# Kernel tuning notes

Hardware: AMD Instinct MI355X
Metric: run time of the kernel (lower is better)

The kernel has to match this reference:

```python
"""Two-layer chunk-causal hybrid encoder trunk.

Even layers: one combined input projection feeding two parallel head groups,
  (A) chunked gMLP spatial gating (4 groups, 128-position blocks, block-lower-triangular
      chunk mask) and (B) Conformer convolution module (GLU -> causal depthwise conv(31)
      -> LayerNorm -> swish). Outputs are concatenated into one output projection.
Odd layers: S5-style block-diagonal complex state-space layer (groups of 16 channels,
  64-dim complex diagonal state per group, ZOH, associative scan) -> GELU -> GLU output
  projection.
Every layer then cross-attends (4 heads) into the memory tokens and runs a SwiGLU FFN.
Pre-RMSNorm on every sub-layer, plain residual adds, final RMSNorm.

Inputs:  x (BATCH, SEQ, D_MODEL), mem (BATCH, MEM_LEN, D_MODEL), plus parameters.
Output:  (BATCH, SEQ, D_MODEL).
"""
import math
import jax, jax.numpy as jnp
from jax import lax

D_MODEL = 1024
BATCH = 8
SEQ = 4096
DEPTH = 2

CHUNK = 64
MEM_LEN = 256
EPS = 1e-6
A_WIDTH = 512
A_GROUPS = 4
A_GROUP_DIM = A_WIDTH // A_GROUPS
GMLP_BLOCK = 128
B_WIDTH = 512
CONV_WIDTH = 31
MIX_WIDTH = A_WIDTH + B_WIDTH
IN_WIDTH = 2 * A_WIDTH + 2 * B_WIDTH
C_WIDTH = 512
C_GROUP_CH = 16
C_GROUPS = C_WIDTH // C_GROUP_CH
C_STATE = 64
DT_MIN = 1e-3
DT_MAX = 1e-1
CA_HEADS = 4
CA_HEAD_DIM = D_MODEL // CA_HEADS
FFN_HIDDEN = -(-8 * D_MODEL // (3 * 256)) * 256
N_EVEN = (DEPTH + 1) // 2
N_ODD = DEPTH // 2


def rmsnorm(x, g):
    xf = x.astype(jnp.float32)
    y = xf * lax.rsqrt(jnp.mean(xf * xf, axis=-1, keepdims=True) + EPS)
    return (y * g.astype(jnp.float32)).astype(x.dtype)


def layernorm(x, g=None, b=None):
    xf = x.astype(jnp.float32)
    mu = jnp.mean(xf, axis=-1, keepdims=True)
    xc = xf - mu
    y = xc * lax.rsqrt(jnp.mean(xc * xc, axis=-1, keepdims=True) + EPS)
    if g is not None:
        y = y * g.astype(jnp.float32) + b.astype(jnp.float32)
    return y.astype(x.dtype)


def gmlp_spatial_gate(u, v, w_s, b_s):
    bn, s, _ = v.shape
    v = layernorm(v)
    v = v.reshape(bn, s // GMLP_BLOCK, GMLP_BLOCK, A_GROUPS, A_GROUP_DIM)
    chunk_id = jnp.arange(GMLP_BLOCK) // CHUNK
    mask = chunk_id[None, :] <= chunk_id[:, None]
    w = jnp.where(mask[None], w_s, jnp.zeros_like(w_s))
    sg = jnp.einsum('gij,bnjgc->bnigc', w, v) + b_s.T[None, None, :, :, None]
    return u * sg.reshape(bn, s, A_WIDTH)


def conformer_conv(a, g, conv_w, conv_b, ln_g, ln_b):
    h = a * jax.nn.sigmoid(g)
    h = lax.conv_general_dilated(
        h, conv_w[:, None, :].astype(h.dtype), window_strides=(1,),
        padding=[(CONV_WIDTH - 1, 0)], dimension_numbers=('NWC', 'WIO', 'NWC'),
        feature_group_count=B_WIDTH) + conv_b
    h = layernorm(h, ln_g, ln_b)
    return jax.nn.silu(h)


def _complex_affine_combine(e1, e2):
    a1r, a1i, b1r, b1i = e1
    a2r, a2i, b2r, b2i = e2
    ar = a1r * a2r - a1i * a2i
    ai = a1r * a2i + a1i * a2r
    br = a2r * b1r - a2i * b1i + b2r
    bi = a2r * b1i + a2i * b1r + b2i
    return (ar, ai, br, bi)


def s5_layer(u, lam_re, lam_im, log_dt, b_re, b_im, c_re, c_im, d_skip):
    bn, s, _ = u.shape
    f32 = jnp.float32
    uf = u.astype(f32)
    dt = jnp.exp(log_dt.astype(f32))[:, None]
    lr = lam_re.astype(f32)
    li = lam_im.astype(f32)
    mag = jnp.exp(lr * dt)
    ar = mag * jnp.cos(li * dt)
    ai = mag * jnp.sin(li * dt)
    den = lr * lr + li * li
    qr = ((ar - 1.0) * lr + ai * li) / den
    qi = (ai * lr - (ar - 1.0) * li) / den
    br_ = b_re.astype(f32)
    bi_ = b_im.astype(f32)
    bbr = qr[..., None] * br_ - qi[..., None] * bi_
    bbi = qr[..., None] * bi_ + qi[..., None] * br_
    ug = uf.reshape(bn, s, C_GROUPS, C_GROUP_CH).transpose(1, 0, 2, 3)
    bu_r = jnp.einsum('sbgc,gpc->sbgp', ug, bbr)
    bu_i = jnp.einsum('sbgc,gpc->sbgp', ug, bbi)
    a_r = jnp.broadcast_to(ar[None, None], (s, 1, C_GROUPS, C_STATE))
    a_i = jnp.broadcast_to(ai[None, None], (s, 1, C_GROUPS, C_STATE))
    _, _, xr, xi = lax.associative_scan(_complex_affine_combine, (a_r, a_i, bu_r, bu_i), axis=0)
    y = (jnp.einsum('sbgp,gcp->sbgc', xr, c_re.astype(f32))
         - jnp.einsum('sbgp,gcp->sbgc', xi, c_im.astype(f32)))
    y = y.transpose(1, 0, 2, 3).reshape(bn, s, C_WIDTH) + d_skip.astype(f32) * uf
    return y.astype(u.dtype)


def cross_attention(xn, memn, wq, wk, wv, wo):
    bn, s, _ = xn.shape
    m = memn.shape[1]
    q = (xn @ wq).reshape(bn, s, CA_HEADS, CA_HEAD_DIM)
    k = (memn @ wk).reshape(bn, m, CA_HEADS, CA_HEAD_DIM)
    v = (memn @ wv).reshape(bn, m, CA_HEADS, CA_HEAD_DIM)
    sc = jnp.einsum('bshd,bmhd->bhsm', q, k).astype(jnp.float32) * (CA_HEAD_DIM ** -0.5)
    p = jax.nn.softmax(sc, axis=-1).astype(v.dtype)
    o = jnp.einsum('bhsm,bmhd->bshd', p, v).reshape(bn, s, D_MODEL)
    return o @ wo


def swiglu(xn, wg, wu, wd):
    return (jax.nn.silu(xn @ wg) * (xn @ wu)) @ wd


def setup_inputs(seed: int = 0) -> dict:
    key = jax.random.key(seed)
    ks = iter(jax.random.split(key, 48))

    def nrm(shape, scale):
        return jax.random.normal(next(ks), shape, jnp.float32) * scale

    def gain(shape):
        return 1.0 + nrm(shape, 0.02)

    d, h = D_MODEL, FFN_HIDDEN
    inp = {}
    inp['x'] = nrm((BATCH, SEQ, d), 1.0)
    inp['mem'] = nrm((BATCH, MEM_LEN, d), 1.0)
    inp['e_norm'] = gain((N_EVEN, d))
    inp['e_w_in'] = nrm((N_EVEN, d, IN_WIDTH), d ** -0.5)
    inp['e_gmlp_w'] = nrm((N_EVEN, A_GROUPS, GMLP_BLOCK, GMLP_BLOCK), 0.5 * GMLP_BLOCK ** -0.5)
    inp['e_gmlp_b'] = gain((N_EVEN, A_GROUPS, GMLP_BLOCK))
    inp['e_conv_w'] = nrm((N_EVEN, CONV_WIDTH, B_WIDTH), CONV_WIDTH ** -0.5)
    inp['e_conv_b'] = nrm((N_EVEN, B_WIDTH), 0.02)
    inp['e_conv_ln_g'] = gain((N_EVEN, B_WIDTH))
    inp['e_conv_ln_b'] = nrm((N_EVEN, B_WIDTH), 0.02)
    inp['e_w_out'] = nrm((N_EVEN, MIX_WIDTH, d), MIX_WIDTH ** -0.5)
    inp['o_norm'] = gain((N_ODD, d))
    inp['o_w_in'] = nrm((N_ODD, d, C_WIDTH), d ** -0.5)
    inp['o_lam_re'] = -0.5 + nrm((N_ODD, C_GROUPS, C_STATE), 0.01)
    inp['o_lam_im'] = (math.pi * jnp.arange(C_STATE, dtype=jnp.float32))[None, None, :] + nrm((N_ODD, C_GROUPS, C_STATE), 0.01)
    inp['o_log_dt'] = jax.random.uniform(next(ks), (N_ODD, C_GROUPS), jnp.float32, math.log(DT_MIN), math.log(DT_MAX))
    inp['o_b_re'] = nrm((N_ODD, C_GROUPS, C_STATE, C_GROUP_CH), (2 * C_GROUP_CH) ** -0.5)
    inp['o_b_im'] = nrm((N_ODD, C_GROUPS, C_STATE, C_GROUP_CH), (2 * C_GROUP_CH) ** -0.5)
    inp['o_c_re'] = nrm((N_ODD, C_GROUPS, C_GROUP_CH, C_STATE), (2 * C_STATE) ** -0.5)
    inp['o_c_im'] = nrm((N_ODD, C_GROUPS, C_GROUP_CH, C_STATE), (2 * C_STATE) ** -0.5)
    inp['o_d'] = gain((N_ODD, C_WIDTH))
    inp['o_w_out'] = nrm((N_ODD, C_WIDTH, 2 * d), C_WIDTH ** -0.5)
    inp['ca_norm'] = gain((DEPTH, d))
    inp['ca_mem_norm'] = gain((DEPTH, d))
    inp['ca_wq'] = nrm((DEPTH, d, d), d ** -0.5)
    inp['ca_wk'] = nrm((DEPTH, d, d), d ** -0.5)
    inp['ca_wv'] = nrm((DEPTH, d, d), d ** -0.5)
    inp['ca_wo'] = nrm((DEPTH, d, d), d ** -0.5)
    inp['ffn_norm'] = gain((DEPTH, d))
    inp['ffn_w_gate'] = nrm((DEPTH, d, h), d ** -0.5)
    inp['ffn_w_up'] = nrm((DEPTH, d, h), d ** -0.5)
    inp['ffn_w_down'] = nrm((DEPTH, h, d), h ** -0.5)
    inp['final_norm'] = gain((d,))
    return inp


def reference(x, mem, e_norm, e_w_in, e_gmlp_w, e_gmlp_b, e_conv_w, e_conv_b, e_conv_ln_g,
              e_conv_ln_b, e_w_out, o_norm, o_w_in, o_lam_re, o_lam_im, o_log_dt, o_b_re,
              o_b_im, o_c_re, o_c_im, o_d, o_w_out, ca_norm, ca_mem_norm, ca_wq, ca_wk, ca_wv,
              ca_wo, ffn_norm, ffn_w_gate, ffn_w_up, ffn_w_down, final_norm):
    for i in range(DEPTH):
        j = i // 2
        if i % 2 == 0:
            hn = rmsnorm(x, e_norm[j])
            proj = hn @ e_w_in[j]
            a_u, a_v, b_a, b_g = jnp.split(proj, [A_WIDTH, 2 * A_WIDTH, 2 * A_WIDTH + B_WIDTH], axis=-1)
            out_a = gmlp_spatial_gate(jax.nn.gelu(a_u), jax.nn.gelu(a_v), e_gmlp_w[j], e_gmlp_b[j])
            out_b = conformer_conv(b_a, b_g, e_conv_w[j], e_conv_b[j], e_conv_ln_g[j], e_conv_ln_b[j])
            mix = jnp.concatenate([out_a, out_b], axis=-1) @ e_w_out[j]
        else:
            hn = rmsnorm(x, o_norm[j])
            u = hn @ o_w_in[j]
            y = s5_layer(u, o_lam_re[j], o_lam_im[j], o_log_dt[j], o_b_re[j], o_b_im[j],
                         o_c_re[j], o_c_im[j], o_d[j])
            o = jax.nn.gelu(y) @ o_w_out[j]
            mix = o[..., :D_MODEL] * jax.nn.sigmoid(o[..., D_MODEL:])
        x = x + mix
        x = x + cross_attention(rmsnorm(x, ca_norm[i]), rmsnorm(mem, ca_mem_norm[i]),
                                ca_wq[i], ca_wk[i], ca_wv[i], ca_wo[i])
        x = x + swiglu(rmsnorm(x, ffn_norm[i]), ffn_w_gate[i], ffn_w_up[i], ffn_w_down[i])
    return rmsnorm(x, final_norm)
```

## Files before the change

kernel.hip:

```cpp
#include <hip/hip_runtime.h>
#include <hip/hip_cooperative_groups.h>
#include <cstdio>
#include <cstdint>
namespace cg = cooperative_groups;

#ifndef MK_MULTI
#define MK_MULTI 0
#endif
#ifndef MK_ALIGN
#define MK_ALIGN true
#endif
#ifndef MK_CGSYNC
#define MK_CGSYNC 0
#endif

#define LAS __attribute__((address_space(3)))
typedef unsigned short bf16_t;
typedef short bf16x8 __attribute__((ext_vector_type(8)));
typedef float f32x4 __attribute__((ext_vector_type(4)));
typedef float f32x2 __attribute__((ext_vector_type(2)));
typedef unsigned u32x4 __attribute__((ext_vector_type(4)));
typedef unsigned u32x2 __attribute__((ext_vector_type(2)));

constexpr int T = 32768, D = 1024, SEQ = 4096, NB = 8, MT = 2048, FH = 2816;
constexpr float EPS = 1e-6f;
constexpr int SL = 32;
constexpr int NCH = T / SL;
constexpr int AK = SL * 16 + 128;

constexpr size_t MiB = 1u << 20;
constexpr size_t WS_WIN0 = 0, WS_WOUT0 = 4 * MiB, WS_WOIN = 6 * MiB, WS_WOOUT = 7 * MiB, WS_WQ = 9 * MiB, WS_WK = 13 * MiB, WS_WV = 17 * MiB, WS_WO = 21 * MiB;
constexpr size_t WS_WGU = 25 * MiB, WS_WD = 47 * MiB, WS_GW = 58 * MiB, WS_AL = 59 * MiB, WS_BT3 = 60 * MiB, WS_GM = 80 * MiB, WS_MEMN = 88 * MiB, WS_KL = 92 * MiB, WS_VT = 100 * MiB;
constexpr size_t WS_XB = 110 * MiB, WS_QO = 174 * MiB, WS_P = 238 * MiB, WS_R0 = 302 * MiB;
constexpr size_t WS_HM = WS_R0, WS_U = WS_R0, WS_V = WS_R0 + 32 * MiB, WS_H = WS_R0 + 64 * MiB, WS_MIX = WS_R0 + 96 * MiB;
constexpr size_t WS_ACOMB = WS_R0, WS_XLOC = WS_R0 + 40 * MiB, WS_Y = WS_R0 + 56 * MiB;
constexpr size_t WS_SS = WS_R0 + 176 * MiB, WS_VST = WS_SS + 2 * MiB, WS_BAR = WS_VST + 1 * MiB, WS_END = WS_BAR + 1 * MiB;
constexpr size_t WGU_L = (size_t)2 * FH * D * 2, WD_L = (size_t)D * FH * 2, WSQ_L = (size_t)D * D * 2;

constexpr int RING_BYTES = 131072, XCH_OFF = RING_BYTES, MISC_OFF = RING_BYTES + 8192, LDS_BYTES = 147456;

__device__ __forceinline__ unsigned cvt_pk_bf16(float lo, float hi) { unsigned r; asm volatile("v_cvt_pk_bf16_f32 %0, %1, %2" : "=v"(r) : "v"(lo), "v"(hi)); return r; }
__device__ __forceinline__ float bf2f(unsigned short b) { return __builtin_bit_cast(float, (unsigned)b << 16); }
__device__ __forceinline__ float bflo(unsigned w) { return __builtin_bit_cast(float, w << 16); }
__device__ __forceinline__ float bfhi(unsigned w) { return __builtin_bit_cast(float, w & 0xffff0000u); }
__device__ __forceinline__ float sigmoid_f(float x) { return __builtin_amdgcn_rcpf(1.0f + __expf(-x)); }
__device__ __forceinline__ float silu_f(float x) { return x * sigmoid_f(x); }
__device__ __forceinline__ float gelu_f(float x) { return x * sigmoid_f(1.5957691216f * (x + 0.044715f * x * x * x)); }
typedef unsigned long long u64;
__device__ __forceinline__ void fx_add(u64* p, float q) { atomicAdd(p, (u64)(long long)(q * 16777216.0f)); }
__device__ __forceinline__ float fx_get(const u64* p) { return (float)(long long)(*p) * (1.0f / 16777216.0f); }
__device__ __forceinline__ float wave_sum(float v) {
#pragma unroll
    for (int o = 1; o < 64; o <<= 1) v += __shfl_xor(v, o);
    return v;
}
__device__ __forceinline__ u32x4 pack8(f32x4 a, f32x4 b) { u32x4 w; w.x = cvt_pk_bf16(a[0], a[1]); w.y = cvt_pk_bf16(a[2], a[3]); w.z = cvt_pk_bf16(b[0], b[1]); w.w = cvt_pk_bf16(b[2], b[3]); return w; }

namespace pg8 {
constexpr int BM = 256, BK = 64, HALF = 128, HTB = HALF * BK * 2, NXCD = 8, WGM = 8;
__device__ __forceinline__ int lds_byte(int r, int c) { const int st = (r >> 4) * 2 + (c >> 5), rr = r & 15, cc = c & 31, ob = rr * 64 + cc * 2; return st * 1024 + (ob ^ (((ob >> 9) & 1) << 5)); }
__device__ __forceinline__ void stage_rc(int b, int& R, int& C) { const int st = b / 1024, sb = b % 1024, swz = sb ^ (((sb >> 9) & 1) << 5); R = (st >> 1) * 16 + swz / 64; C = (st & 1) * 32 + (swz % 64) / 2; }
__device__ __forceinline__ int perm32(int rho) { const int n = rho >> 4, i = rho & 15; return 8 * (i >> 2) + 4 * n + (i & 3); }

struct Unit { int pm, pn, z; };
struct Gemm { const bf16_t* A; const bf16_t* Bt; int lda, ldb, K, nz0; long sAz0, sAz1, sBz0, sBz1; };
struct Sched {
    int nM, nN, per, total, G, c;
    __device__ __forceinline__ void init(int nM_, int nN_, int nz, int G_, int c_) { nM = nM_; nN = nN_; per = nM_ * nN_; total = per * nz; G = G_; c = c_; }
    __device__ __forceinline__ bool next(int i, Unit& u) const {
        const long L = (long)i * G + c; if (L >= total) return false;
        const int z = (int)(L / per); int wgid = (int)(L % per);
        { const int q = per / NXCD, r = per % NXCD, xcd = wgid % NXCD, off = wgid / NXCD; wgid = (xcd < r ? xcd * (q + 1) : r * (q + 1) + (xcd - r) * q) + off; }
        const int nig = WGM * nN, gid = wgid / nig, fm = gid * WGM, gsz = (nM - fm) < WGM ? (nM - fm) : WGM;
        u.pm = fm + ((wgid % nig) % gsz); u.pn = (wgid % nig) / gsz; u.z = z; return true;
    }
};

template <bool ALIGN, class Epi>
__device__ __forceinline__ void gemm_phase(LAS unsigned char* lds, const Gemm g, const Sched& S, const Epi& E, const int tid) {
    const int wid = __builtin_amdgcn_readfirstlane(tid >> 6), lane = tid & 63, wr = wid >> 2, wc = wid & 3, fr = lane & 15, fq = lane >> 4;
    const int nt = g.K / BK;
    unsigned voffA[2], voffB[2];
#pragma unroll
    for (int i = 0; i < 2; ++i) { int R, C; stage_rc(tid * 16 + i * 8192, R, C); const int Rb = (R & ~31) + perm32(R & 31);
        voffA[i] = (unsigned)(R * g.lda + C) * 2u; voffB[i] = (unsigned)(Rb * g.ldb + C) * 2u; }
    const size_t kstep = (size_t)(BK * 2);
    const size_t hsA = (size_t)HALF * g.lda * 2, hsB = (size_t)HALF * g.ldb * 2;
    const unsigned ldsw = (unsigned)wid * 1024u;
    const int aoff = lds_byte(wr * 64 + fr, fq * 8), boff = lds_byte(wc * 32 + fr, fq * 8);
#define PG8_SA(b, h) (((b) * 2 + (h)) * HTB)
#define PG8_SB(b, h) ((4 + (b) * 2 + (h)) * HTB)
#define PG8_STAGE(bufoff, gbase, voff) do { _Pragma("unroll") for (int _i = 0; _i < 2; ++_i) \
        __builtin_amdgcn_global_load_lds((const unsigned*)((const char*)(gbase) + (voff)[_i]), (LAS unsigned*)(lds + (bufoff) + ldsw + _i * 8192), 16, 0, 0); } while (0)
#define PG8_LDA(dst, b, h) do { _Pragma("unroll") for (int m = 0; m < 4; ++m) _Pragma("unroll") for (int k = 0; k < 2; ++k) dst[m][k] = *(const LAS bf16x8*)(lds + PG8_SA(b, h) + aoff + m * 2048 + k * 1024); } while (0)
#define PG8_LDB(dst, b, h) do { _Pragma("unroll") for (int n = 0; n < 2; ++n) _Pragma("unroll") for (int k = 0; k < 2; ++k) dst[n][k] = *(const LAS bf16x8*)(lds + PG8_SB(b, h) + boff + n * 2048 + k * 1024); } while (0)
#define PG8_MMA(ai, bj, At, Bt) do { __builtin_amdgcn_s_setprio(1); _Pragma("unroll") for (int m = 0; m < 4; ++m) _Pragma("unroll") for (int n = 0; n < 2; ++n) _Pragma("unroll") for (int k = 0; k < 2; ++k) \
        acc[ai][bj][m][n] = __builtin_amdgcn_mfma_f32_16x16x32_bf16(Bt[n][k], At[m][k], acc[ai][bj][m][n], 0, 0, 0); __builtin_amdgcn_s_setprio(0); } while (0)
#define PG8_WAIT_V(n) asm volatile("s_waitcnt vmcnt(" #n ")" ::: "memory")
#define PG8_WAIT_L(n) asm volatile("s_waitcnt lgkmcnt(" #n ")" ::: "memory")
#define PG8_BAR __builtin_amdgcn_s_barrier()
#define PG8_SCHED __builtin_amdgcn_sched_barrier(0)
#define PG8_UA(u) ((const char*)g.A + 2 * ((size_t)((u).z % g.nz0) * g.sAz0 + (size_t)((u).z / g.nz0) * g.sAz1 + (size_t)(u).pm * BM * g.lda))
#define PG8_UB(u) ((const char*)g.Bt + 2 * ((size_t)((u).z % g.nz0) * g.sBz0 + (size_t)((u).z / g.nz0) * g.sBz1 + (size_t)(u).pn * BM * g.ldb))
    Unit cur, nxt; int ui = 0;
    if (!S.next(0, cur)) return;
    f32x4 acc[2][2][4][2];
#pragma unroll
    for (int a = 0; a < 2; ++a)
#pragma unroll
        for (int b = 0; b < 2; ++b)
#pragma unroll
            for (int m = 0; m < 4; ++m)
#pragma unroll
                for (int n = 0; n < 2; ++n) acc[a][b][m][n] = (f32x4){0.f, 0.f, 0.f, 0.f};
    bf16x8 At[4][2], B0[2][2], B1[2][2];
    const char* cA = PG8_UA(cur); const char* cB = PG8_UB(cur);
    PG8_STAGE(PG8_SB(0, 0), cB, voffB); PG8_STAGE(PG8_SB(0, 1), cB + hsB, voffB); PG8_STAGE(PG8_SA(0, 0), cA, voffA); PG8_STAGE(PG8_SA(0, 1), cA + hsA, voffA);
    if (wr == 1) PG8_BAR;
    PG8_WAIT_V(2); PG8_BAR;
    PG8_STAGE(PG8_SB(1, 0), cB + kstep, voffB); PG8_STAGE(PG8_SA(1, 0), cA + kstep, voffA); PG8_STAGE(PG8_SB(1, 1), cB + hsB + kstep, voffB);
    PG8_WAIT_V(6); PG8_BAR;
    for (;;) {
        const bool has_next = S.next(ui + 1, nxt);
        const char* nA = has_next ? PG8_UA(nxt) : cA; const char* nB = has_next ? PG8_UB(nxt) : cB;
        for (int t = 0; t < nt; t += 2) {
            const bool last = (t == nt - 2);
            const char* a1 = cA + (size_t)(t + 1) * kstep;
            const char* a2 = last ? nA : cA + (size_t)(t + 2) * kstep; const char* b2 = last ? nB : cB + (size_t)(t + 2) * kstep;
            const char* a3 = a2 + kstep; const char* b3 = b2 + kstep;
            PG8_LDB(B0, 0, 0); PG8_LDB(B1, 0, 1); PG8_SCHED; PG8_LDA(At, 0, 0); PG8_STAGE(PG8_SA(1, 1), a1 + hsA, voffA);
            PG8_WAIT_V(8); PG8_WAIT_L(0); PG8_BAR; PG8_MMA(0, 0, At, B0); PG8_MMA(0, 1, At, B1); PG8_BAR; PG8_SCHED;
            PG8_LDA(At, 0, 1); PG8_STAGE(PG8_SB(0, 0), b2, voffB); PG8_STAGE(PG8_SB(0, 1), b2 + hsB, voffB); PG8_STAGE(PG8_SA(0, 0), a2, voffA);
            PG8_WAIT_V(8); PG8_WAIT_L(0); PG8_BAR; PG8_MMA(1, 0, At, B0); PG8_MMA(1, 1, At, B1); PG8_BAR; PG8_SCHED;
            PG8_LDB(B0, 1, 0); PG8_LDB(B1, 1, 1); PG8_SCHED; PG8_LDA(At, 1, 0); PG8_STAGE(PG8_SA(0, 1), a2 + hsA, voffA);
            PG8_WAIT_V(8); PG8_WAIT_L(0); PG8_BAR; PG8_MMA(0, 0, At, B0); PG8_MMA(0, 1, At, B1); PG8_BAR; PG8_SCHED;
            PG8_LDA(At, 1, 1); PG8_STAGE(PG8_SB(1, 0), b3, voffB); PG8_STAGE(PG8_SB(1, 1), b3 + hsB, voffB); PG8_STAGE(PG8_SA(1, 0), a3, voffA);
            PG8_WAIT_V(8); PG8_WAIT_L(0); PG8_BAR; PG8_MMA(1, 0, At, B0); PG8_MMA(1, 1, At, B1); PG8_BAR; PG8_SCHED;
        }
        if (ALIGN) { if (wr == 0) PG8_BAR; }
        E(acc, cur, wr, wc, fr, fq, lds);
        if (!has_next) break;
#pragma unroll
        for (int a = 0; a < 2; ++a)
#pragma unroll
            for (int b = 0; b < 2; ++b)
#pragma unroll
                for (int m = 0; m < 4; ++m)
#pragma unroll
                    for (int n = 0; n < 2; ++n) acc[a][b][m][n] = (f32x4){0.f, 0.f, 0.f, 0.f};
        cur = nxt; cA = nA; cB = nB; ++ui;
        if (ALIGN) { if (wr == 1) PG8_BAR; }
    }
    PG8_WAIT_V(0);
    if (!ALIGN) { if (wr == 0) PG8_BAR; }
    PG8_BAR;
#undef PG8_SA
#undef PG8_SB
#undef PG8_STAGE
#undef PG8_LDA
#undef PG8_LDB
#undef PG8_MMA
#undef PG8_UA
#undef PG8_UB
}

typedef f32x4 Acc[2][2][4][2];
#define EPI_ARGS Acc& acc, const Unit& u, int wr, int wc, int fr, int fq, LAS unsigned char* lds
__device__ __forceinline__ int efence() { asm volatile("" ::: "memory"); return 1; }
#define ROWLOOP _Pragma("unroll") for (int ai = 0; ai < 2; ++ai) _Pragma("unroll") for (int m = 0; m < 4; ++m) for (int once_ = efence(); once_; once_ = 0)

struct EpiIn0 {
    const u64* ss; bf16_t* U; bf16_t* V; bf16_t* H; u64* vst;
    __device__ __forceinline__ void operator()(EPI_ARGS) const {
        const int row0 = u.pm * 256 + wr * 64 + fr;
        if (u.pn < 4) {
            bf16_t* dst = (u.pn < 2) ? U : V; const int col0 = (u.pn & 1) * 256 + wc * 32 + 8 * fq; const bool st = u.pn >= 2;
            ROWLOOP { const int row = row0 + ai * 128 + m * 16; const float rs = rsqrtf(fx_get(ss + row) * (1.0f / D) + EPS); float s = 0.f, q = 0.f;
#pragma unroll
                for (int bj = 0; bj < 2; ++bj) { f32x4 v0 = acc[ai][bj][m][0] * rs, v1 = acc[ai][bj][m][1] * rs;
#pragma unroll
                    for (int e = 0; e < 4; ++e) { v0[e] = gelu_f(v0[e]); v1[e] = gelu_f(v1[e]); s += v0[e] + v1[e]; q += v0[e] * v0[e] + v1[e] * v1[e]; }
                    *(u32x4*)(dst + (size_t)row * 512 + col0 + bj * 128) = pack8(v0, v1); }
                if (st) { s += __shfl_xor(s, 16); s += __shfl_xor(s, 32); q += __shfl_xor(q, 16); q += __shfl_xor(q, 32);
                    if (fq == 0) { fx_add(vst + 2 * row, s); fx_add(vst + 2 * row + 1, q); } }
            }
        } else {
            const int col0 = (u.pn - 4) * 128 + wc * 32 + 8 * fq;
            ROWLOOP { const int row = row0 + ai * 128 + m * 16; const float rs = rsqrtf(fx_get(ss + row) * (1.0f / D) + EPS); f32x4 h0, h1;
#pragma unroll
                for (int e = 0; e < 4; ++e) { h0[e] = acc[ai][0][m][0][e] * rs * sigmoid_f(acc[ai][1][m][0][e] * rs); h1[e] = acc[ai][0][m][1][e] * rs * sigmoid_f(acc[ai][1][m][1][e] * rs); }
                *(u32x4*)(H + (size_t)row * 512 + col0) = pack8(h0, h1); }
        }
    }
};
__device__ __forceinline__ void unpack8(u32x4 b, f32x4& o0, f32x4& o1) { o0 = (f32x4){bflo(b.x), bfhi(b.x), bflo(b.y), bfhi(b.y)}; o1 = (f32x4){bflo(b.z), bfhi(b.z), bflo(b.w), bfhi(b.w)}; }
template <bool GLU> struct EpiRes {
    bf16_t* xb; u64* ss;
    __device__ __forceinline__ void operator()(EPI_ARGS) const {
        const int row0 = u.pm * 256 + wr * 64 + fr;
        ROWLOOP { const int row = row0 + ai * 128 + m * 16; float q = 0.f;
            if (GLU) { const size_t off = (size_t)row * D + u.pn * 128 + wc * 32 + 8 * fq;
                f32x4 o0, o1; unpack8(*(const u32x4*)(xb + off), o0, o1);
#pragma unroll
                for (int e = 0; e < 4; ++e) { o0[e] += acc[ai][0][m][0][e] * sigmoid_f(acc[ai][1][m][0][e]); o1[e] += acc[ai][0][m][1][e] * sigmoid_f(acc[ai][1][m][1][e]);
                    q += o0[e] * o0[e] + o1[e] * o1[e]; }
                *(u32x4*)(xb + off) = pack8(o0, o1);
            } else {
#pragma unroll
                for (int bj = 0; bj < 2; ++bj) { const size_t off = (size_t)row * D + u.pn * 256 + bj * 128 + wc * 32 + 8 * fq;
                    f32x4 o0, o1; unpack8(*(const u32x4*)(xb + off), o0, o1); o0 += acc[ai][bj][m][0]; o1 += acc[ai][bj][m][1];
#pragma unroll
                    for (int e = 0; e < 4; ++e) q += o0[e] * o0[e] + o1[e] * o1[e];
                    *(u32x4*)(xb + off) = pack8(o0, o1); }
            }
            q += __shfl_xor(q, 16); q += __shfl_xor(q, 32);
            if (fq == 0) fx_add(ss + row, q);
        }
    }
};
struct EpiStore {
    bf16_t* O; int ldc, nz0; long sz0, sz1; const u64* ss; float scale;
    __device__ __forceinline__ void operator()(EPI_ARGS) const {
        bf16_t* base = O + (size_t)(u.z % nz0) * sz0 + (size_t)(u.z / nz0) * sz1; const int row0 = u.pm * 256 + wr * 64 + fr, col0 = u.pn * 256 + wc * 32 + 8 * fq;
        ROWLOOP { const int row = row0 + ai * 128 + m * 16; const float rs = ss ? rsqrtf(fx_get(ss + row) * (1.0f / D) + EPS) * scale : scale;
#pragma unroll
            for (int bj = 0; bj < 2; ++bj) *(u32x4*)(base + (size_t)row * ldc + col0 + bj * 128) = pack8(acc[ai][bj][m][0] * rs, acc[ai][bj][m][1] * rs); }
    }
};
struct EpiSoftmax {
    bf16_t* P;
    __device__ __forceinline__ void operator()(EPI_ARGS) const {
        LAS float* X = (LAS float*)(lds + XCH_OFF); LAS float* Y = X + 1024;
        ROWLOOP { const int r = ai * 128 + wr * 64 + m * 16 + fr; float mx = -3.0e38f;
#pragma unroll
            for (int bj = 0; bj < 2; ++bj)
#pragma unroll
                for (int n = 0; n < 2; ++n)
#pragma unroll
                    for (int e = 0; e < 4; ++e) mx = fmaxf(mx, acc[ai][bj][m][n][e]);
            mx = fmaxf(mx, __shfl_xor(mx, 16)); mx = fmaxf(mx, __shfl_xor(mx, 32));
            if (fq == 0) X[r * 4 + wc] = mx; }
        asm volatile("s_waitcnt lgkmcnt(0)" ::: "memory"); __builtin_amdgcn_s_barrier(); asm volatile("" ::: "memory");
        ROWLOOP { const int r = ai * 128 + wr * 64 + m * 16 + fr; const f32x4 xm = *(const LAS f32x4*)(X + r * 4); const float mx = fmaxf(fmaxf(xm[0], xm[1]), fmaxf(xm[2], xm[3])); float s = 0.f;
#pragma unroll
            for (int bj = 0; bj < 2; ++bj)
#pragma unroll
                for (int n = 0; n < 2; ++n)
#pragma unroll
                    for (int e = 0; e < 4; ++e) { const float p = __expf(acc[ai][bj][m][n][e] - mx); acc[ai][bj][m][n][e] = p; s += p; }
            s += __shfl_xor(s, 16); s += __shfl_xor(s, 32);
            if (fq == 0) Y[r * 4 + wc] = s; }
        asm volatile("s_waitcnt lgkmcnt(0)" ::: "memory"); __builtin_amdgcn_s_barrier(); asm volatile("" ::: "memory");
        bf16_t* base = P + (size_t)u.z * SEQ * 256;
        ROWLOOP { const int r = ai * 128 + wr * 64 + m * 16 + fr; const f32x4 ys = *(const LAS f32x4*)(Y + r * 4); const float inv = 1.0f / ((ys[0] + ys[1]) + (ys[2] + ys[3]));
#pragma unroll
            for (int bj = 0; bj < 2; ++bj) *(u32x4*)(base + (size_t)(u.pm * 256 + r) * 256 + bj * 128 + wc * 32 + 8 * fq) = pack8(acc[ai][bj][m][0] * inv, acc[ai][bj][m][1] * inv); }
    }
};
struct EpiFfn1 {
    const u64* ss; bf16_t* HM;
    __device__ __forceinline__ void operator()(EPI_ARGS) const {
        const int row0 = u.pm * 256 + wr * 64 + fr, col0 = u.pn * 128 + wc * 32 + 8 * fq;
        ROWLOOP { const int row = row0 + ai * 128 + m * 16; const float rs = rsqrtf(fx_get(ss + row) * (1.0f / D) + EPS); f32x4 h0, h1;
#pragma unroll
            for (int e = 0; e < 4; ++e) { h0[e] = silu_f(acc[ai][0][m][0][e] * rs) * (acc[ai][1][m][0][e] * rs); h1[e] = silu_f(acc[ai][0][m][1][e] * rs) * (acc[ai][1][m][1][e] * rs); }
            *(u32x4*)(HM + (size_t)row * FH + col0) = pack8(h0, h1); }
    }
};
struct EpiOin {
    const u64* ss; bf16_t* AC;
    __device__ __forceinline__ void operator()(EPI_ARGS) const {
        const int row0 = u.pm * 256 + wr * 64 + fr;
        ROWLOOP { const int row = row0 + ai * 128 + m * 16; const float rs = rsqrtf(fx_get(ss + row) * (1.0f / D) + EPS);
#pragma unroll
            for (int bj = 0; bj < 2; ++bj) { const int col = u.pn * 256 + bj * 128 + wc * 32 + 8 * fq;
                *(u32x4*)(AC + (size_t)(col >> 4) * NCH * AK + (size_t)(row / SL) * AK + (row % SL) * 16 + (col & 8)) = pack8(acc[ai][bj][m][0] * rs, acc[ai][bj][m][1] * rs); } }
    }
};
struct EpiS5State {
    float* XL;
    __device__ __forceinline__ void operator()(EPI_ARGS) const {
        const int row0 = u.pm * 256 + wr * 64 + fr, col0 = wc * 32 + 8 * fq;
        ROWLOOP { const int row = row0 + ai * 128 + m * 16; float* p = XL + (size_t)u.z * NCH * 128 + (size_t)row * 128 + col0;
            *(f32x4*)p = acc[ai][0][m][0]; *(f32x4*)(p + 4) = acc[ai][0][m][1]; }
    }
};
struct EpiS5Out {
    const bf16_t* AC; const float* dsk; bf16_t* Y;
    __device__ __forceinline__ void operator()(EPI_ARGS) const {
        const int g = u.z, row0 = u.pm * 256 + wr * 64 + fr;
        ROWLOOP { const int row = row0 + ai * 128 + m * 16;
#pragma unroll
            for (int bj = 0; bj < 2; ++bj) { const int col = u.pn * 256 + bj * 128 + wc * 32 + 8 * fq, k = col >> 4, ch = g * 16 + (col & 8);
                const u32x4 uu = *(const u32x4*)(AC + (size_t)g * NCH * AK + (size_t)row * AK + col);
                const f32x4 d0 = *(const f32x4*)(dsk + ch), d1 = *(const f32x4*)(dsk + ch + 4);
                f32x4 y0 = acc[ai][bj][m][0], y1 = acc[ai][bj][m][1];
                y0[0] += d0[0] * bflo(uu.x); y0[1] += d0[1] * bfhi(uu.x); y0[2] += d0[2] * bflo(uu.y); y0[3] += d0[3] * bfhi(uu.y);
                y1[0] += d1[0] * bflo(uu.z); y1[1] += d1[1] * bfhi(uu.z); y1[2] += d1[2] * bflo(uu.w); y1[3] += d1[3] * bfhi(uu.w);
#pragma unroll
                for (int e = 0; e < 4; ++e) { y0[e] = gelu_f(y0[e]); y1[e] = gelu_f(y1[e]); }
                *(u32x4*)(Y + (size_t)(row * SL + k) * 512 + ch) = pack8(y0, y1); } }
    }
};
}

#define XB_TMO      128
#define XB_XCNT(j)  (256  + 64 * (j))
#define XB_XSUB(j)  (1280 + 64 * (j))
#define XB_XGEN(j)  (2304 + 64 * (j))
#define XB_TOP      3328
#define XB_TOPGEN   3392
#define XCD_BAR_WORDS 3456
#define XB_SPIN_CAP (1u << 22)
__device__ __forceinline__ unsigned xb_ld(unsigned* p)              { return __hip_atomic_load(p, __ATOMIC_RELAXED, __HIP_MEMORY_SCOPE_AGENT); }
__device__ __forceinline__ unsigned xb_add(unsigned* p, unsigned v) { return __hip_atomic_fetch_add(p, v, __ATOMIC_RELAXED, __HIP_MEMORY_SCOPE_AGENT); }
__device__ __forceinline__ unsigned xb_xcc_id() { return (unsigned)__builtin_amdgcn_s_getreg((3 << 11) | 20) & 0xFu; }
#define XB_SPIN(cond, bar) do { unsigned _sp = 0; while (cond) { __builtin_amdgcn_s_sleep(1); \
    if ((++_sp & 255u) == 0u) { if (xb_ld(&(bar)[XB_TMO])) break; if (_sp > XB_SPIN_CAP) { atomicAdd(&(bar)[XB_TMO], 1u); break; } } } } while (0)
struct XcdBarrier { unsigned* bar; unsigned x; volatile LAS unsigned* st; };
__device__ __forceinline__ XcdBarrier xcd_barrier_post(unsigned* bar, volatile LAS unsigned* st) {
    XcdBarrier b; b.bar = bar; b.x = xb_xcc_id(); b.st = st;
    if (threadIdx.x == 0) (void)xb_add(&bar[XB_XCNT(b.x)], 1u);
    return b;
}
__device__ __forceinline__ void xcd_barrier_complete(unsigned* bar, unsigned x, unsigned& nloc, unsigned& nx) {
    const unsigned G = gridDim.x * gridDim.y * gridDim.z;
    unsigned sum, cnt, mine, sp = 0u;
    for (;;) {
        sum = 0u; cnt = 0u; mine = 0u;
#pragma unroll
        for (unsigned j = 0; j < 16; ++j) { const unsigned c = xb_ld(&bar[XB_XCNT(j)]); sum += c; cnt += (c > 0u) ? 1u : 0u; mine = (j == x) ? c : mine; }
        if (sum == G) break;
        __builtin_amdgcn_s_sleep(1);
        if ((++sp & 255u) == 0u) { if (xb_ld(&bar[XB_TMO])) break; if (sp > XB_SPIN_CAP) { atomicAdd(&bar[XB_TMO], 1u); break; } }
    }
    nloc = mine > 0u ? mine : 1u; nx = cnt > 0u ? cnt : 1u;
}
__device__ __forceinline__ void xcd_barrier(const XcdBarrier& b) {
    asm volatile("s_waitcnt vmcnt(0)" ::: "memory");
    __syncthreads();
    if (threadIdx.x == 0) {
        unsigned* bar = b.bar;
        __builtin_amdgcn_s_waitcnt(0);
        unsigned nloc = b.st[0], nx = b.st[1];
        if (nloc == 0u) { xcd_barrier_complete(bar, b.x, nloc, nx); b.st[0] = nloc; b.st[1] = nx; }
        const unsigned old = xb_add(&bar[XB_XSUB(b.x)], 1u);
        const unsigned gen = old / nloc;
        if (old + 1u == (gen + 1u) * nloc) {
            __builtin_amdgcn_fence(__ATOMIC_RELEASE, "agent");
            asm volatile("s_waitcnt vmcnt(0)" ::: "memory");
            const unsigned og = xb_add(&bar[XB_TOP], 1u);
            const unsigned tg = og / nx;
            if (og + 1u == (tg + 1u) * nx) xb_add(&bar[XB_TOPGEN], 1u);
            else XB_SPIN(xb_ld(&bar[XB_TOPGEN]) == tg, bar);
            __builtin_amdgcn_fence(__ATOMIC_ACQUIRE, "agent");
            xb_add(&bar[XB_XGEN(b.x)], 1u);
            asm volatile("s_waitcnt vmcnt(0)" ::: "memory");
        } else {
            XB_SPIN(xb_ld(&bar[XB_XGEN(b.x)]) == gen, bar);
            __builtin_amdgcn_fence(__ATOMIC_ACQUIRE, "agent");
            asm volatile("s_waitcnt vmcnt(0)" ::: "memory");
        }
    }
    __syncthreads();
}

struct ConvP { const float* W; bf16_t* WT; const float* gain; int K, ldn, cs, nblk, mode, roff, r; };
__device__ __forceinline__ void conv_load(const ConvP& p, float (&v)[32], int lane) {
    const int kb = p.r / p.nblk, nb = p.r % p.nblk; const float* src = p.W + (size_t)(64 * kb + (lane >> 5)) * p.ldn + p.cs + 32 * nb + (lane & 31);
#pragma unroll
    for (int i = 0; i < 32; ++i) v[i] = src[(size_t)(2 * i) * p.ldn];
}
__device__ __forceinline__ void conv_store(const ConvP& p, const float (&v)[32], LAS float* scr, int lane) {
    const int kb = p.r / p.nblk, nb = p.r % p.nblk, k0 = 64 * kb, c0 = 32 * nb, c = lane & 7;
    f32x4 g0 = {1.f, 1.f, 1.f, 1.f}, g1 = g0;
    if (p.gain) { g0 = *(const f32x4*)(p.gain + k0 + 8 * c); g1 = *(const f32x4*)(p.gain + k0 + 8 * c + 4); }
#pragma unroll
    for (int i = 0; i < 32; ++i) scr[(2 * i + (lane >> 5)) * 33 + (lane & 31)] = v[i];
    asm volatile("s_waitcnt lgkmcnt(0)" ::: "memory");
    const int drow = p.roff + (p.mode == 0 ? c0 : ((c0 >> 7) * 256 + (p.mode - 1) * 128 + (c0 & 127)));
#pragma unroll
    for (int j = 0; j < 4; ++j) { const int n = (lane >> 3) + 8 * j; const LAS float* s = scr + (8 * c) * 33 + n;
        u32x4 o; o.x = cvt_pk_bf16(s[0 * 33] * g0[0], s[1 * 33] * g0[1]); o.y = cvt_pk_bf16(s[2 * 33] * g0[2], s[3 * 33] * g0[3]); o.z = cvt_pk_bf16(s[4 * 33] * g1[0], s[5 * 33] * g1[1]); o.w = cvt_pk_bf16(s[6 * 33] * g1[2], s[7 * 33] * g1[3]);
        *(u32x4*)(p.WT + (size_t)(drow + n) * p.K + k0 + 8 * c) = o; }
    asm volatile("s_waitcnt lgkmcnt(0)" ::: "memory");
}
template <bool NORM, int R> __device__ __forceinline__ void rows_to_bf16(const float* x0, bf16_t* o0, u64* ssq, int lane) {
    f32x4 v[R][4]; float s[R];
#pragma unroll
    for (int r = 0; r < R; ++r) { const f32x4* xr = (const f32x4*)(x0 + (size_t)r * D) + lane;
#pragma unroll
        for (int j = 0; j < 4; ++j) v[r][j] = xr[64 * j]; }
#pragma unroll
    for (int r = 0; r < R; ++r) { float a = 0.f;
#pragma unroll
        for (int j = 0; j < 4; ++j) a += (v[r][j][0] * v[r][j][0] + v[r][j][1] * v[r][j][1]) + (v[r][j][2] * v[r][j][2] + v[r][j][3] * v[r][j][3]);
        s[r] = wave_sum(a); }
#pragma unroll
    for (int r = 0; r < R; ++r) { const float rs = NORM ? rsqrtf(s[r] * (1.0f / D) + EPS) : 1.0f; u32x2* o = (u32x2*)(o0 + (size_t)r * D) + lane;
#pragma unroll
        for (int j = 0; j < 4; ++j) { u32x2 w; w.x = cvt_pk_bf16(v[r][j][0] * rs, v[r][j][1] * rs); w.y = cvt_pk_bf16(v[r][j][2] * rs, v[r][j][3] * rs); o[64 * j] = w; }
        if (ssq && lane == 0) ssq[r] = (u64)(long long)(s[r] * 16777216.0f); }
}
__device__ __forceinline__ void cis_f(float ang, float& c, float& s) {
    float rev = ang * 0.15915494309189535f; rev = rev - rintf(rev);
    const float x = rev * 6.283185307179586f;
    const float h = x * 0.25f, h2 = h * h;
    float sh = h * (1.0f + h2 * (-1.6666667e-1f + h2 * (8.3333333e-3f + h2 * (-1.9841270e-4f + h2 * 2.7557319e-6f))));
    float ch = 1.0f + h2 * (-0.5f + h2 * (4.1666667e-2f + h2 * (-1.3888889e-3f + h2 * (2.4801587e-5f + h2 * -2.7557319e-7f))));
    float s2 = 2.f * sh * ch, c2 = 1.f - 2.f * sh * sh;
    s = 2.f * s2 * c2; c = 1.f - 2.f * s2 * s2;
}
__device__ __forceinline__ void s5_setup(int g, LAS unsigned char* lds, const float* lam_re, const float* lam_im, const float* log_dt, const float* b_re, const float* b_im, const float* c_re, const float* c_im,
                                         bf16_t* BT3, bf16_t* GM, float* AL, int tid) {
    LAS float* pwr = (LAS float*)lds; LAS float* pwi = pwr + 33 * 64; LAS float* Bbr = pwi + 33 * 64; LAS float* Bbi = Bbr + 1024; LAS float* Cr = Bbi + 1024; LAS float* Ci = Cr + 1024; LAS float* Kd = Ci + 1024;
    const float dt = __expf(log_dt[g]);
    for (int idx = tid; idx < 33 * 64; idx += 512) { const int d = idx >> 6, p = idx & 63; const float lr = lam_re[g * 64 + p], li = lam_im[g * 64 + p];
        const float mag = __expf(lr * dt * (float)d); float c, s; cis_f(li * dt * (float)d, c, s); pwr[idx] = mag * c; pwi[idx] = mag * s; }
    for (int idx = tid; idx < 1024; idx += 512) { const int p = idx >> 4; const float lr = lam_re[g * 64 + p], li = lam_im[g * 64 + p];
        const float mag = __expf(lr * dt); float c, s; cis_f(li * dt, c, s); const float ar = mag * c, ai = mag * s, den = lr * lr + li * li;
        const float qr = ((ar - 1.0f) * lr + ai * li) / den, qi = (ai * lr - (ar - 1.0f) * li) / den;
        const float br = b_re[g * 1024 + idx], bi = b_im[g * 1024 + idx];
        Bbr[idx] = qr * br - qi * bi; Bbi[idx] = qr * bi + qi * br;
        Cr[idx] = c_re[g * 1024 + idx]; Ci[idx] = c_im[g * 1024 + idx]; }
    __syncthreads();
    for (int idx = tid; idx < 32 * 256; idx += 512) { const int d = idx >> 8, co = (idx >> 4) & 15, ci = idx & 15; float a = 0.f;
        for (int p = 0; p < 64; ++p) { const float cr = Cr[co * 64 + p], cim = Ci[co * 64 + p], pr = pwr[d * 64 + p], pi = pwi[d * 64 + p];
            const float tr = cr * pr - cim * pi, ti = cr * pi + cim * pr; a += tr * Bbr[p * 16 + ci] - ti * Bbi[p * 16 + ci]; }
        Kd[idx] = a; }
    __syncthreads();
    bf16_t* bt = BT3 + (size_t)g * 512 * AK;
    for (int idx = tid; idx < 512 * (AK / 8); idx += 512) { const int n = idx / (AK / 8), q = idx % (AK / 8), kk0 = q * 8, k = n >> 4, co = n & 15; float v[8];
        if (kk0 < 512) { const int j = kk0 >> 4, ci0 = kk0 & 15;
#pragma unroll
            for (int e = 0; e < 8; ++e) v[e] = (j <= k) ? Kd[(k - j) * 256 + co * 16 + ci0 + e] : 0.f;
        } else { const int p0 = kk0 - 512;
#pragma unroll
            for (int e = 0; e < 8; ++e) { const int p = (p0 & 63) + e; const float cr = Cr[co * 64 + p], cim = Ci[co * 64 + p], pr = pwr[(k + 1) * 64 + p], pi = pwi[(k + 1) * 64 + p];
                v[e] = (p0 < 64) ? (cr * pr - cim * pi) : -(cr * pi + cim * pr); } }
        u32x4 w; w.x = cvt_pk_bf16(v[0], v[1]); w.y = cvt_pk_bf16(v[2], v[3]); w.z = cvt_pk_bf16(v[4], v[5]); w.w = cvt_pk_bf16(v[6], v[7]);
        *(u32x4*)(bt + (size_t)n * AK + kk0) = w; }
    bf16_t* gm = GM + (size_t)g * 256 * 512;
    for (int idx = tid; idx < 256 * 64; idx += 512) { const int n = idx >> 6, q = idx & 63, kk0 = q * 8; float v[8];
        if (n < 128) { const int p = n & 63, j = kk0 >> 4, ci0 = kk0 & 15; const float pr = pwr[(SL - 1 - j) * 64 + p], pi = pwi[(SL - 1 - j) * 64 + p];
#pragma unroll
            for (int e = 0; e < 8; ++e) { const float br = Bbr[p * 16 + ci0 + e], bi = Bbi[p * 16 + ci0 + e]; v[e] = (n < 64) ? (pr * br - pi * bi) : (pr * bi + pi * br); }
        } else {
#pragma unroll
            for (int e = 0; e < 8; ++e) v[e] = 0.f; }
        u32x4 w; w.x = cvt_pk_bf16(v[0], v[1]); w.y = cvt_pk_bf16(v[2], v[3]); w.z = cvt_pk_bf16(v[4], v[5]); w.w = cvt_pk_bf16(v[6], v[7]);
        *(u32x4*)(gm + (size_t)n * 512 + kk0) = w; }
    if (tid < 64) { AL[(g * 64 + tid) * 2] = pwr[SL * 64 + tid]; AL[(g * 64 + tid) * 2 + 1] = pwi[SL * 64 + tid]; }
    __syncthreads();
}

__device__ __forceinline__ void gmlp_unit(int unit, LAS unsigned char* lds, const bf16_t* U, const bf16_t* V, const u64* vst, const bf16_t* GW, const float* gb, bf16_t* MIX, int tid) {
    const int g = unit & 3, t0 = (unit >> 2) * 128, lane = tid & 63, wid = tid >> 6;
    LAS bf16_t* vT = (LAS bf16_t*)lds;
#pragma unroll
    for (int e = 0; e < 4; ++e) { const int q = tid + 512 * e, j = q >> 4, c8 = (q & 15) * 8;
        const u32x4 raw = *(const u32x4*)(V + (size_t)(t0 + j) * 512 + g * 128 + c8);
        const float s = fx_get(vst + 2 * (t0 + j)), ss = fx_get(vst + 2 * (t0 + j) + 1), mean = s * (1.0f / 512.0f), var = ss * (1.0f / 512.0f) - mean * mean, rstd = rsqrtf(fmaxf(var, 0.f) + EPS);
        float v[8] = {bflo(raw.x), bfhi(raw.x), bflo(raw.y), bfhi(raw.y), bflo(raw.z), bfhi(raw.z), bflo(raw.w), bfhi(raw.w)};
#pragma unroll
        for (int i = 0; i < 8; i += 2) { const unsigned pk = cvt_pk_bf16((v[i] - mean) * rstd, (v[i + 1] - mean) * rstd); vT[(c8 + i) * 136 + j] = (bf16_t)(pk & 0xffffu); vT[(c8 + i + 1) * 136 + j] = (bf16_t)(pk >> 16); } }
    __syncthreads();
    const int il = lane & 15, kq = lane >> 4, i = wid * 16 + il;
    bf16x8 wf[4];
#pragma unroll
    for (int ks = 0; ks < 4; ++ks) wf[ks] = *(const bf16x8*)(GW + (size_t)g * 16384 + (size_t)i * 128 + ks * 32 + kq * 8);
    const float bias = gb[g * 128 + i];
#pragma unroll 2
    for (int nt = 0; nt < 8; ++nt) { f32x4 a = {0.f, 0.f, 0.f, 0.f};
#pragma unroll
        for (int ks = 0; ks < 4; ++ks) { const bf16x8 vf = *(const LAS bf16x8*)(vT + (nt * 16 + il) * 136 + ks * 32 + kq * 8); a = __builtin_amdgcn_mfma_f32_16x16x32_bf16(vf, wf[ks], a, 0, 0, 0); }
        const size_t tok = (size_t)(t0 + i); const int c = g * 128 + nt * 16 + kq * 4;
        const u32x2 uu = *(const u32x2*)(U + tok * 512 + c);
        u32x2 o; o.x = cvt_pk_bf16(bflo(uu.x) * (a[0] + bias), bfhi(uu.x) * (a[1] + bias)); o.y = cvt_pk_bf16(bflo(uu.y) * (a[2] + bias), bfhi(uu.y) * (a[3] + bias));
        *(u32x2*)(MIX + tok * 1024 + c) = o; }
    __syncthreads();
}
__device__ __forceinline__ void conv_unit(int unit, LAS unsigned char* lds, const bf16_t* H, const float* cw, const float* cb, const float* lng, const float* lnb, bf16_t* MIX, int tid) {
    const int t0 = unit * 32, s0 = t0 % SEQ, lane = tid & 63, wid = tid >> 6;
    LAS bf16_t* hin = (LAS bf16_t*)lds;
    LAS float* cout = (LAS float*)(lds + 62 * 1024);
    for (int q = tid; q < 62 * 64; q += 512) { const int r = q >> 6, c8 = (q & 63) * 8; u32x4 v = {0u, 0u, 0u, 0u};
        if (s0 - 30 + r >= 0) v = *(const u32x4*)(H + (size_t)(t0 - 30 + r) * 512 + c8);
        *(LAS u32x4*)(hin + r * 512 + c8) = v; }
    float w[31];
#pragma unroll
    for (int k = 0; k < 31; ++k) w[k] = cw[k * 512 + tid];
    const float bias = cb[tid];
    __syncthreads();
#pragma unroll 1
    for (int tg = 0; tg < 4; ++tg) { float x[38];
#pragma unroll
        for (int r = 0; r < 38; ++r) x[r] = bf2f(hin[(tg * 8 + r) * 512 + tid]);
#pragma unroll
        for (int o = 0; o < 8; ++o) { float a = bias;
#pragma unroll
            for (int k = 0; k < 31; ++k) a += w[k] * x[o + k];
            cout[(tg * 8 + o) * 516 + tid] = a; } }
    __syncthreads();
#pragma unroll 1
    for (int tt = 0; tt < 4; ++tt) { const int row = wid * 4 + tt; const f32x4 v0 = *(const LAS f32x4*)(cout + row * 516 + lane * 8), v1 = *(const LAS f32x4*)(cout + row * 516 + lane * 8 + 4);
        const float mean = wave_sum((v0[0] + v0[1]) + (v0[2] + v0[3]) + (v1[0] + v1[1]) + (v1[2] + v1[3])) * (1.0f / 512.0f);
        const f32x4 d0 = v0 - mean, d1 = v1 - mean;
        const float var = wave_sum((d0[0] * d0[0] + d0[1] * d0[1]) + (d0[2] * d0[2] + d0[3] * d0[3]) + (d1[0] * d1[0] + d1[1] * d1[1]) + (d1[2] * d1[2] + d1[3] * d1[3])) * (1.0f / 512.0f);
        const float rstd = rsqrtf(var + EPS);
        const f32x4 g0 = *(const f32x4*)(lng + lane * 8), g1 = *(const f32x4*)(lng + lane * 8 + 4), b0 = *(const f32x4*)(lnb + lane * 8), b1 = *(const f32x4*)(lnb + lane * 8 + 4);
        f32x4 y0 = d0 * rstd * g0 + b0, y1 = d1 * rstd * g1 + b1;
#pragma unroll
        for (int e = 0; e < 4; ++e) { y0[e] = silu_f(y0[e]); y1[e] = silu_f(y1[e]); }
        *(u32x4*)(MIX + (size_t)(t0 + row) * 1024 + 512 + lane * 8) = pack8(y0, y1); }
    __syncthreads();
}

struct Args { const float* in[33]; float* out; unsigned char* ws; int ph_lo, ph_hi; };
constexpr int NPHASE = 27;

typedef const __attribute__((address_space(4))) Args* KArgP;
__device__ __forceinline__ KArgP fresh_args() { KArgP p = (KArgP)__builtin_amdgcn_kernarg_segment_ptr(); asm volatile("" : "+s"(p)); return p; }

__global__ void __launch_bounds__(512, 2) trunk_fwd(Args args_unused) {
    extern __shared__ __attribute__((aligned(16))) unsigned char lds_raw[];
    LAS unsigned char* lds = (LAS unsigned char*)lds_raw;
    cg::grid_group grid = cg::this_grid();
    { volatile LAS unsigned* MISC0 = (volatile LAS unsigned*)(lds + MISC_OFF); if (threadIdx.x < 32) MISC0[threadIdx.x] = 0u; }
    __syncthreads();
    int lo, hi;
    { KArgP ap = fresh_args(); lo = ap->ph_lo; hi = ap->ph_hi; }
#if !MK_MULTI && !MK_CGSYNC
    { KArgP ap = fresh_args(); (void)xcd_barrier_post((unsigned*)(ap->ws + WS_BAR), (volatile LAS unsigned*)(lds + MISC_OFF) + 8); }
#endif
    int nsync = 0;
#if MK_MULTI
#define SEAM(k) do { } while (0)
#elif MK_CGSYNC
#define SEAM(k) do { if (rep_ + 1 == nrep_ && (k) + 1 < hi) grid.sync(); } while (0)
#else
#define SEAM(k) do { if (rep_ + 1 == nrep_ && (k) + 1 < hi) { if (hi > 1000) grid.sync(); else { KArgP ap_ = fresh_args(); XcdBarrier xb_; xb_.bar = (unsigned*)(ap_->ws + WS_BAR); xb_.x = xb_xcc_id(); xb_.st = (volatile LAS unsigned*)(lds + MISC_OFF) + 8; xcd_barrier(xb_); } ++nsync; } } while (0)
#endif
#ifndef ONLY
#define ONLY -1
#endif
#ifndef REPMASK
#define REPMASK 0
#endif
#define PHASE(id, k) if ((ONLY < 0 || ONLY == (id)) && lo <= (k) && (k) < hi) for (int rep_ = 0, nrep_ = (((REPMASK) >> (id)) & 1) ? 2 : 1; rep_ < nrep_; ++rep_)
    (void)nsync;
#define LOCALS KArgP ap = fresh_args(); unsigned char* ws = ap->ws; float* out = ap->out; const float* x_in = ap->in[0]; \
    int tid_ = threadIdx.x, G_ = gridDim.x, bx_ = blockIdx.x; asm volatile("" : "+v"(tid_), "+s"(G_), "+s"(bx_)); \
    const int tid = tid_, lane = tid & 63, wave = __builtin_amdgcn_readfirstlane(tid >> 6), G = G_, bx = bx_, gw = bx * 8 + wave, NGW = G * 8; \
    bf16_t* XB = (bf16_t*)(ws + WS_XB); u64* SS = (u64*)(ws + WS_SS); u64* VST = (u64*)(ws + WS_VST); bf16_t* QO = (bf16_t*)(ws + WS_QO); bf16_t* Pb = (bf16_t*)(ws + WS_P); \
    bf16_t* HM = (bf16_t*)(ws + WS_HM); bf16_t* MEMN = (bf16_t*)(ws + WS_MEMN); bf16_t* KL = (bf16_t*)(ws + WS_KL); bf16_t* VT = (bf16_t*)(ws + WS_VT); \
    bf16_t* U = (bf16_t*)(ws + WS_U); bf16_t* V = (bf16_t*)(ws + WS_V); bf16_t* H = (bf16_t*)(ws + WS_H); bf16_t* MIX = (bf16_t*)(ws + WS_MIX); \
    bf16_t* AC = (bf16_t*)(ws + WS_ACOMB); float* XL = (float*)(ws + WS_XLOC); bf16_t* Y = (bf16_t*)(ws + WS_Y); u64* SSa = SS + (size_t)(3 * l) * T; \
    (void)out; (void)x_in; (void)lane; (void)gw; (void)NGW; (void)XB; (void)VST; (void)QO; (void)Pb; (void)HM; (void)MEMN; (void)KL; (void)VT; (void)U; (void)V; (void)H; (void)MIX; (void)AC; (void)XL; (void)Y; (void)SSa; (void)wave;

    PHASE(0, 0) { const int l = 0; LOCALS
        { f32x4* z = (f32x4*)(SS + T); const int n4 = 7 * T * 2 / 4; for (int i = bx * 512 + tid; i < n4; i += G * 512) z[i] = (f32x4){0.f, 0.f, 0.f, 0.f};
          f32x4* z2 = (f32x4*)VST; const int m4 = 2 * T * 2 / 4; for (int i = bx * 512 + tid; i < m4; i += G * 512) z2[i] = (f32x4){0.f, 0.f, 0.f, 0.f}; }
        LAS float* scr = (LAS float*)(lds + wave * 16384);
#define CONVJOB(Wp, K_, ldn_, cs_, nc_, WTp, mode_, roff_, gain_) { const int nblk_ = (nc_) / 32, cnt_ = ((K_) / 64) * nblk_; \
            if (r >= 0 && r < cnt_) { cp.W = (Wp); cp.WT = (bf16_t*)(WTp); cp.gain = (gain_); cp.K = (K_); cp.ldn = (ldn_); cp.cs = (cs_); cp.nblk = nblk_; cp.mode = (mode_); cp.roff = (roff_); cp.r = r; } r -= cnt_; }
#define CONVLOOKUP(cp, it_) { int r = (it_); \
            CONVJOB(ap->in[3], 1024, 2048, 0, 1024, ws + WS_WIN0, 0, 0, ap->in[2]); \
            CONVJOB(ap->in[3], 1024, 2048, 1024, 512, ws + WS_WIN0, 1, 1024, ap->in[2]); \
            CONVJOB(ap->in[3], 1024, 2048, 1536, 512, ws + WS_WIN0, 2, 1024, ap->in[2]); \
            CONVJOB(ap->in[10], 1024, 1024, 0, 1024, ws + WS_WOUT0, 0, 0, nullptr); \
            CONVJOB(ap->in[12], 1024, 512, 0, 512, ws + WS_WOIN, 0, 0, ap->in[11]); \
            CONVJOB(ap->in[21], 512, 2048, 0, 1024, ws + WS_WOOUT, 1, 0, nullptr); \
            CONVJOB(ap->in[21], 512, 2048, 1024, 1024, ws + WS_WOOUT, 2, 0, nullptr); \
            _Pragma("unroll") for (int l2 = 0; l2 < 2; ++l2) { \
                CONVJOB(ap->in[24] + (size_t)l2 * D * D, 1024, 1024, 0, 1024, ws + WS_WQ + l2 * WSQ_L, 0, 0, ap->in[22] + l2 * D); \
                CONVJOB(ap->in[25] + (size_t)l2 * D * D, 1024, 1024, 0, 1024, ws + WS_WK + l2 * WSQ_L, 0, 0, ap->in[23] + l2 * D); \
                CONVJOB(ap->in[26] + (size_t)l2 * D * D, 1024, 1024, 0, 1024, ws + WS_WV + l2 * WSQ_L, 0, 0, ap->in[23] + l2 * D); \
                CONVJOB(ap->in[27] + (size_t)l2 * D * D, 1024, 1024, 0, 1024, ws + WS_WO + l2 * WSQ_L, 0, 0, nullptr); \
                CONVJOB(ap->in[29] + (size_t)l2 * D * FH, 1024, FH, 0, FH, ws + WS_WGU + l2 * WGU_L, 1, 0, ap->in[28] + l2 * D); \
                CONVJOB(ap->in[30] + (size_t)l2 * D * FH, 1024, FH, 0, FH, ws + WS_WGU + l2 * WGU_L, 2, 0, ap->in[28] + l2 * D); \
                CONVJOB(ap->in[31] + (size_t)l2 * FH * D, FH, 1024, 0, 1024, ws + WS_WD + l2 * WD_L, 0, 0, nullptr); } }
        constexpr int NITEMS = 512 + 256 + 256 + 512 + 256 + 256 + 256 + 2 * (4 * 512 + 3 * 1408);
        for (int it = gw; it < NITEMS; it += 4 * NGW) {
            ConvP c0{}, c1{}, c2{}, c3{}; float v0[32], v1[32], v2[32], v3[32];
            const bool h1 = it + NGW < NITEMS, h2 = it + 2 * NGW < NITEMS, h3 = it + 3 * NGW < NITEMS;
            { ConvP cp{}; CONVLOOKUP(cp, it); c0 = cp; } conv_load(c0, v0, lane);
            if (h1) { ConvP cp{}; CONVLOOKUP(cp, it + NGW); c1 = cp; conv_load(c1, v1, lane); }
            if (h2) { ConvP cp{}; CONVLOOKUP(cp, it + 2 * NGW); c2 = cp; conv_load(c2, v2, lane); }
            if (h3) { ConvP cp{}; CONVLOOKUP(cp, it + 3 * NGW); c3 = cp; conv_load(c3, v3, lane); }
            conv_store(c0, v0, scr, lane);
            if (h1) conv_store(c1, v1, scr, lane);
            if (h2) conv_store(c2, v2, scr, lane);
            if (h3) conv_store(c3, v3, scr, lane);
        }
        { const int nb5 = (G > 64) ? G - 32 : G;
          if (bx < nb5) { const int NW5 = nb5 * 8;
              for (int m = gw * 4; m < T; m += NW5 * 4) rows_to_bf16<false, 4>(x_in + (size_t)m * D, XB + (size_t)m * D, SS + m, lane);
              for (int m = gw * 4; m < MT; m += NW5 * 4) rows_to_bf16<true, 4>(ap->in[1] + (size_t)m * D, MEMN + (size_t)m * D, nullptr, lane); } }
        { bf16_t* GW = (bf16_t*)(ws + WS_GW); const float* w = ap->in[4];
          for (int i = bx * 512 + tid; i < 4 * 128 * 128 / 2; i += G * 512) { const int e = 2 * i, ii = (e >> 7) & 127, jj = e & 127; const bool keep = (jj >> 6) <= (ii >> 6);
              ((unsigned*)GW)[i] = keep ? cvt_pk_bf16(w[e], w[e + 1]) : 0u; } }
        __syncthreads();
        for (int g = G - 1 - bx; g < 32; g += G)
            s5_setup(g, lds, ap->in[13], ap->in[14], ap->in[15], ap->in[16], ap->in[17], ap->in[18], ap->in[19], (bf16_t*)(ws + WS_BT3), (bf16_t*)(ws + WS_GM), (float*)(ws + WS_AL), tid);
        SEAM(0);
    }
    PHASE(1, 1) { const int l = 0; LOCALS
        { pg8::Gemm g{MEMN, (const bf16_t*)(ws + WS_WK), D, D, D, 2, 0, 0, (long)D * D, 0}; pg8::Sched S; S.init(MT / 256, D / 256, 2, G, bx);
          pg8::EpiStore E{KL, D, 2, (long)MT * D, 0, nullptr, 1.0f}; pg8::gemm_phase<MK_ALIGN>(lds, g, S, E, tid); }
        { pg8::Gemm g{(const bf16_t*)(ws + WS_WV), MEMN, D, D, D, 2, (long)D * D, 0, 0, 0}; pg8::Sched S; S.init(D / 256, MT / 256, 2, G, (bx + G / 2) % G);
          pg8::EpiStore E{VT, MT, 2, (long)D * MT, 0, nullptr, 1.0f}; pg8::gemm_phase<MK_ALIGN>(lds, g, S, E, tid); }
        SEAM(1);
    }
#pragma unroll 1
    for (int l = 0; l < 2; ++l) {
        const int pb = 2 + 12 * l;
        if (l == 0) {
            PHASE(2, pb + 0) { LOCALS
                pg8::Gemm g{XB, (const bf16_t*)(ws + WS_WIN0), D, D, D, 1, 0, 0, 0, 0}; pg8::Sched S; S.init(T / 256, 2048 / 256, 1, G, bx);
                pg8::EpiIn0 E{SSa, U, V, H, VST}; pg8::gemm_phase<MK_ALIGN>(lds, g, S, E, tid);
                SEAM(pb + 0);
            }
            PHASE(3, pb + 1) { LOCALS
                for (int i = bx; i < 2048; i += G) {
                    if (i < 1024) gmlp_unit(i, lds, U, V, VST, (const bf16_t*)(ws + WS_GW), ap->in[5], MIX, tid);
                    else conv_unit(i - 1024, lds, H, ap->in[6], ap->in[7], ap->in[8], ap->in[9], MIX, tid);
                }
                SEAM(pb + 1);
            }
            PHASE(4, pb + 2) { LOCALS
                pg8::Gemm g{MIX, (const bf16_t*)(ws + WS_WOUT0), D, D, D, 1, 0, 0, 0, 0}; pg8::Sched S; S.init(T / 256, D / 256, 1, G, bx);
                pg8::EpiRes<false> E{XB, SSa + T}; pg8::gemm_phase<MK_ALIGN>(lds, g, S, E, tid);
                SEAM(pb + 2);
            }
        } else {
            PHASE(5, pb + 0) { LOCALS
                pg8::Gemm g{XB, (const bf16_t*)(ws + WS_WOIN), D, D, D, 1, 0, 0, 0, 0}; pg8::Sched S; S.init(T / 256, 512 / 256, 1, G, bx);
                pg8::EpiOin E{SSa, AC}; pg8::gemm_phase<MK_ALIGN>(lds, g, S, E, tid);
                SEAM(pb + 0);
            }
            PHASE(6, pb + 1) { LOCALS
                pg8::Gemm g{AC, (const bf16_t*)(ws + WS_GM), AK, 512, 512, 32, (long)NCH * AK, 0, 256L * 512, 0}; pg8::Sched S; S.init(NCH / 256, 1, 32, G, bx);
                pg8::EpiS5State E{XL}; pg8::gemm_phase<MK_ALIGN>(lds, g, S, E, tid);
                SEAM(pb + 1);
            }
            PHASE(7, pb + 2) { LOCALS
                if (wave == 0) {
                    const int idx = bx * 64 + lane;
                    if (idx < NB * 32 * 64) { const int p = idx & 63, g = (idx >> 6) & 31, b = idx >> 11;
                        const float* AL = (const float*)(ws + WS_AL); const float ar = AL[(g * 64 + p) * 2], ai = AL[(g * 64 + p) * 2 + 1];
                        const float* xl = XL + (size_t)g * NCH * 128 + (size_t)(b * (SEQ / SL)) * 128; bf16_t* ac = AC + (size_t)g * NCH * AK + (size_t)(b * (SEQ / SL)) * AK + 512;
                        float xr = 0.f, xi = 0.f;
#pragma unroll 1
                        for (int c0 = 0; c0 < SEQ / SL; c0 += 32) { float lr[32], li[32];
#pragma unroll
                            for (int i = 0; i < 32; ++i) { lr[i] = xl[(size_t)(c0 + i) * 128 + p]; li[i] = xl[(size_t)(c0 + i) * 128 + 64 + p]; }
#pragma unroll
                            for (int i = 0; i < 32; ++i) { const unsigned pk = cvt_pk_bf16(xr, xi); ac[(size_t)(c0 + i) * AK + p] = (bf16_t)(pk & 0xffffu); ac[(size_t)(c0 + i) * AK + 64 + p] = (bf16_t)(pk >> 16);
                                const float nr = ar * xr - ai * xi + lr[i], ni = ar * xi + ai * xr + li[i]; xr = nr; xi = ni; } }
                    }
                }
                SEAM(pb + 2);
            }
            PHASE(8, pb + 3) { LOCALS
                pg8::Gemm g{AC, (const bf16_t*)(ws + WS_BT3), AK, AK, AK, 32, (long)NCH * AK, 0, 512L * AK, 0}; pg8::Sched S; S.init(NCH / 256, 2, 32, G, bx);
                pg8::EpiS5Out E{AC, ap->in[20], Y}; pg8::gemm_phase<MK_ALIGN>(lds, g, S, E, tid);
                SEAM(pb + 3);
            }
            PHASE(9, pb + 4) { LOCALS
                pg8::Gemm g{Y, (const bf16_t*)(ws + WS_WOOUT), 512, 512, 512, 1, 0, 0, 0, 0}; pg8::Sched S; S.init(T / 256, 2048 / 256, 1, G, bx);
                pg8::EpiRes<true> E{XB, SSa + T}; pg8::gemm_phase<MK_ALIGN>(lds, g, S, E, tid);
                SEAM(pb + 4);
            }
        }
        PHASE(10, pb + 5) { LOCALS
            pg8::Gemm g{XB, (const bf16_t*)(ws + WS_WQ + l * WSQ_L), D, D, D, 1, 0, 0, 0, 0}; pg8::Sched S; S.init(T / 256, D / 256, 1, G, bx);
            pg8::EpiStore E{QO, D, 1, 0, 0, SSa + T, 0.0625f}; pg8::gemm_phase<MK_ALIGN>(lds, g, S, E, tid);
            SEAM(pb + 5);
        }
        PHASE(11, pb + 6) { LOCALS
            pg8::Gemm g{QO, KL + (size_t)l * MT * D, D, D, 256, 4, 256, (long)SEQ * D, 256, 256L * D}; pg8::Sched S; S.init(SEQ / 256, 1, 32, G, bx);
            pg8::EpiSoftmax E{Pb}; pg8::gemm_phase<true>(lds, g, S, E, tid);
            SEAM(pb + 6);
        }
        PHASE(12, pb + 7) { LOCALS
            pg8::Gemm g{Pb, VT + (size_t)l * D * MT, 256, MT, 256, 4, (long)SEQ * 256, 4L * SEQ * 256, 256L * MT, 256}; pg8::Sched S; S.init(SEQ / 256, 1, 32, G, bx);
            pg8::EpiStore E{QO, D, 4, 256, (long)SEQ * D, nullptr, 1.0f}; pg8::gemm_phase<MK_ALIGN>(lds, g, S, E, tid);
            SEAM(pb + 7);
        }
        PHASE(13, pb + 8) { LOCALS
            pg8::Gemm g{QO, (const bf16_t*)(ws + WS_WO + l * WSQ_L), D, D, D, 1, 0, 0, 0, 0}; pg8::Sched S; S.init(T / 256, D / 256, 1, G, bx);
            pg8::EpiRes<false> E{XB, SSa + 2 * T}; pg8::gemm_phase<MK_ALIGN>(lds, g, S, E, tid);
            SEAM(pb + 8);
        }
        PHASE(14, pb + 9) { LOCALS
            pg8::Gemm g{XB, (const bf16_t*)(ws + WS_WGU + l * WGU_L), D, D, D, 1, 0, 0, 0, 0}; pg8::Sched S; S.init(T / 256, 2 * FH / 256, 1, G, bx);
            pg8::EpiFfn1 E{SSa + 2 * T, HM}; pg8::gemm_phase<MK_ALIGN>(lds, g, S, E, tid);
            SEAM(pb + 9);
        }
        PHASE(15, pb + 10) { LOCALS
            pg8::Gemm g{HM, (const bf16_t*)(ws + WS_WD + l * WD_L), FH, FH, FH, 1, 0, 0, 0, 0}; pg8::Sched S; S.init(T / 256, D / 256, 1, G, bx);
            pg8::EpiRes<false> E{XB, SSa + 3 * T}; pg8::gemm_phase<MK_ALIGN>(lds, g, S, E, tid);
            SEAM(pb + 10);
        }
    }
    PHASE(16, 26) { const int l = 0; LOCALS
        const u64* ssf = SS + (size_t)6 * T; const float* gf = ap->in[32];
        const f32x4 ga = *(const f32x4*)(gf + 8 * lane), gb = *(const f32x4*)(gf + 8 * lane + 4), gc = *(const f32x4*)(gf + 512 + 8 * lane), gd = *(const f32x4*)(gf + 512 + 8 * lane + 4);
        for (int m = gw * 4; m < T; m += NGW * 4) { u32x4 v[4][2]; float rs[4];
#pragma unroll
            for (int r = 0; r < 4; ++r) { rs[r] = rsqrtf(fx_get(ssf + m + r) * (1.0f / D) + EPS); const bf16_t* xr = XB + (size_t)(m + r) * D + 8 * lane; v[r][0] = *(const u32x4*)xr; v[r][1] = *(const u32x4*)(xr + 512); }
#pragma unroll
            for (int r = 0; r < 4; ++r) { float* orow = out + (size_t)(m + r) * D + 8 * lane; f32x4 a0, a1, b0, b1; pg8::unpack8(v[r][0], a0, a1); pg8::unpack8(v[r][1], b0, b1);
                *(f32x4*)orow = a0 * rs[r] * ga; *(f32x4*)(orow + 4) = a1 * rs[r] * gb; *(f32x4*)(orow + 512) = b0 * rs[r] * gc; *(f32x4*)(orow + 516) = b1 * rs[r] * gd; } }
    }
}

extern "C" void kernel_launch(void* const* d_in, const int* in_sizes, int n_in, void* d_out, int out_size, void* d_ws, size_t ws_size, hipStream_t stream) {
    static int grid = 0;
    if (grid == 0) {
        if (n_in != 33 || in_sizes[0] != T * D || out_size != T * D || ws_size < WS_END) { fprintf(stderr, "kernel_launch: unexpected shapes (n_in %d, in0 %d, out %d, ws %zu < %zu)\n", n_in, n_in > 0 ? in_sizes[0] : -1, out_size, ws_size, (size_t)WS_END); grid = -1; return; }
        int dev = 0, cus = 0, per_cu = 0;
        hipGetDevice(&dev); hipDeviceGetAttribute(&cus, hipDeviceAttributeMultiprocessorCount, dev);
        if (hipFuncSetAttribute((const void*)trunk_fwd, hipFuncAttributeMaxDynamicSharedMemorySize, LDS_BYTES) != hipSuccess) { fprintf(stderr, "kernel_launch: hipFuncSetAttribute failed\n"); grid = -1; return; }
        if (hipOccupancyMaxActiveBlocksPerMultiprocessor(&per_cu, (const void*)trunk_fwd, 512, LDS_BYTES) != hipSuccess || per_cu < 1) { fprintf(stderr, "kernel_launch: occupancy query says %d\n", per_cu); per_cu = 1; }
        (void)hipGetLastError();
        grid = cus * 1;
        if (grid <= 0) grid = 256;
    }
    if (grid < 0) return;
    Args a{};
    for (int i = 0; i < 33; ++i) a.in[i] = (const float*)d_in[i];
    a.out = (float*)d_out; a.ws = (unsigned char*)d_ws;
#if !MK_MULTI && !MK_CGSYNC
    (void)hipMemsetAsync((char*)d_ws + WS_BAR, 0, XCD_BAR_WORDS * 4, stream);
#endif
#if MK_MULTI
    for (int p = 0; p < NPHASE; ++p) {
        if (p == 5 || p == 6 || p == 13 || p == 25) continue;
        a.ph_lo = p; a.ph_hi = p + 1; void* kargs[] = {&a};
        hipError_t e = hipLaunchCooperativeKernel((const void*)trunk_fwd, dim3(grid), dim3(512), kargs, LDS_BYTES, stream);
        if (e != hipSuccess) { fprintf(stderr, "kernel_launch: launch of phase %d failed: %s\n", p, hipGetErrorString(e)); break; }
    }
#else
    a.ph_lo = 0; a.ph_hi = NPHASE; void* kargs[] = {&a};
    hipError_t e = hipLaunchCooperativeKernel((const void*)trunk_fwd, dim3(grid), dim3(512), kargs, LDS_BYTES, stream);
    if (e != hipSuccess) fprintf(stderr, "kernel_launch: cooperative launch failed: %s (grid %d)\n", hipGetErrorString(e), grid);
#endif
}
```

Measured before the change: 2.161 ms.

## Fold cross-attention Q·K and V·O weights into memory-side precomputed products

Cross-attention is restructured by precomputing per-head products of the (norm-gain-folded) Wq with the memory keys and of the memory values with Wo. Each layer then runs two wide GEMMs (x against the combined QK weight with a softmax epilogue, then P against the combined VO weight with a residual epilogue) instead of four. The Q projection, the Pb scratch and the separate output projection disappear, cutting phases and grid syncs. The change also adds a new precompute phase, hoists the rsqrt and residual loads in several epilogues ahead of the compute, and reorders the conv and gMLP work scheduling. The trade-off is more FLOPs per token, since K dimension 1024 replaces 256 per head.

```diff
diff --git a/kernel.hip b/kernel.hip
--- a/kernel.hip
+++ b/kernel.hip
@@ -30,8 +30,9 @@
 
 constexpr size_t MiB = 1u << 20;
 constexpr size_t WS_WIN0 = 0, WS_WOUT0 = 4 * MiB, WS_WOIN = 6 * MiB, WS_WOOUT = 7 * MiB, WS_WQ = 9 * MiB, WS_WK = 13 * MiB, WS_WV = 17 * MiB, WS_WO = 21 * MiB;
-constexpr size_t WS_WGU = 25 * MiB, WS_WD = 47 * MiB, WS_GW = 58 * MiB, WS_AL = 59 * MiB, WS_BT3 = 60 * MiB, WS_GM = 80 * MiB, WS_MEMN = 88 * MiB, WS_KL = 92 * MiB, WS_VT = 100 * MiB;
+constexpr size_t WS_WGU = 25 * MiB, WS_WD = 47 * MiB, WS_GW = 58 * MiB, WS_AL = 59 * MiB, WS_BT3 = 60 * MiB, WS_GM = 80 * MiB, WS_MEMN = 88 * MiB, WS_KL = 92 * MiB, WS_VL = 100 * MiB;
 constexpr size_t WS_XB = 110 * MiB, WS_QO = 174 * MiB, WS_P = 238 * MiB, WS_R0 = 302 * MiB;
+constexpr size_t WS_WQK = WS_P, WS_WVO = WS_P + 32 * MiB;
 constexpr size_t WS_HM = WS_R0, WS_U = WS_R0, WS_V = WS_R0 + 32 * MiB, WS_H = WS_R0 + 64 * MiB, WS_MIX = WS_R0 + 96 * MiB;
 constexpr size_t WS_ACOMB = WS_R0, WS_XLOC = WS_R0 + 40 * MiB, WS_Y = WS_R0 + 56 * MiB;
 constexpr size_t WS_SS = WS_R0 + 176 * MiB, WS_VST = WS_SS + 2 * MiB, WS_BAR = WS_VST + 1 * MiB, WS_END = WS_BAR + 1 * MiB;
@@ -169,13 +170,16 @@
 __device__ __forceinline__ int efence() { asm volatile("" ::: "memory"); return 1; }
 #define ROWLOOP _Pragma("unroll") for (int ai = 0; ai < 2; ++ai) _Pragma("unroll") for (int m = 0; m < 4; ++m) for (int once_ = efence(); once_; once_ = 0)
 
+#define LOAD_RS8(rs, ssp, row0) float rs[2][4]; { u64 raw_[2][4]; _Pragma("unroll") for (int ai = 0; ai < 2; ++ai) _Pragma("unroll") for (int m = 0; m < 4; ++m) raw_[ai][m] = (ssp)[(row0) + ai * 128 + m * 16]; \
+    _Pragma("unroll") for (int ai = 0; ai < 2; ++ai) _Pragma("unroll") for (int m = 0; m < 4; ++m) rs[ai][m] = rsqrtf((float)(long long)raw_[ai][m] * (1.0f / 16777216.0f) * (1.0f / D) + EPS); }
 struct EpiIn0 {
     const u64* ss; bf16_t* U; bf16_t* V; bf16_t* H; u64* vst;
     __device__ __forceinline__ void operator()(EPI_ARGS) const {
         const int row0 = u.pm * 256 + wr * 64 + fr;
+        LOAD_RS8(rs8, ss, row0);
         if (u.pn < 4) {
             bf16_t* dst = (u.pn < 2) ? U : V; const int col0 = (u.pn & 1) * 256 + wc * 32 + 8 * fq; const bool st = u.pn >= 2;
-            ROWLOOP { const int row = row0 + ai * 128 + m * 16; const float rs = rsqrtf(fx_get(ss + row) * (1.0f / D) + EPS); float s = 0.f, q = 0.f;
+            ROWLOOP { const int row = row0 + ai * 128 + m * 16; const float rs = rs8[ai][m]; float s = 0.f, q = 0.f;
 #pragma unroll
                 for (int bj = 0; bj < 2; ++bj) { f32x4 v0 = acc[ai][bj][m][0] * rs, v1 = acc[ai][bj][m][1] * rs;
 #pragma unroll
@@ -186,7 +190,7 @@
             }
         } else {
             const int col0 = (u.pn - 4) * 128 + wc * 32 + 8 * fq;
-            ROWLOOP { const int row = row0 + ai * 128 + m * 16; const float rs = rsqrtf(fx_get(ss + row) * (1.0f / D) + EPS); f32x4 h0, h1;
+            ROWLOOP { const int row = row0 + ai * 128 + m * 16; const float rs = rs8[ai][m]; f32x4 h0, h1;
 #pragma unroll
                 for (int e = 0; e < 4; ++e) { h0[e] = acc[ai][0][m][0][e] * rs * sigmoid_f(acc[ai][1][m][0][e] * rs); h1[e] = acc[ai][0][m][1][e] * rs * sigmoid_f(acc[ai][1][m][1][e] * rs); }
                 *(u32x4*)(H + (size_t)row * 512 + col0) = pack8(h0, h1); }
@@ -195,26 +199,37 @@
 };
 __device__ __forceinline__ void unpack8(u32x4 b, f32x4& o0, f32x4& o1) { o0 = (f32x4){bflo(b.x), bfhi(b.x), bflo(b.y), bfhi(b.y)}; o1 = (f32x4){bflo(b.z), bfhi(b.z), bflo(b.w), bfhi(b.w)}; }
 template <bool GLU> struct EpiRes {
-    bf16_t* xb; u64* ss;
+    bf16_t* xb; u64* ss; int zrows;
     __device__ __forceinline__ void operator()(EPI_ARGS) const {
-        const int row0 = u.pm * 256 + wr * 64 + fr;
-        ROWLOOP { const int row = row0 + ai * 128 + m * 16; float q = 0.f;
-            if (GLU) { const size_t off = (size_t)row * D + u.pn * 128 + wc * 32 + 8 * fq;
-                f32x4 o0, o1; unpack8(*(const u32x4*)(xb + off), o0, o1);
-#pragma unroll
-                for (int e = 0; e < 4; ++e) { o0[e] += acc[ai][0][m][0][e] * sigmoid_f(acc[ai][1][m][0][e]); o1[e] += acc[ai][0][m][1][e] * sigmoid_f(acc[ai][1][m][1][e]);
-                    q += o0[e] * o0[e] + o1[e] * o1[e]; }
-                *(u32x4*)(xb + off) = pack8(o0, o1);
-            } else {
-#pragma unroll
-                for (int bj = 0; bj < 2; ++bj) { const size_t off = (size_t)row * D + u.pn * 256 + bj * 128 + wc * 32 + 8 * fq;
-                    f32x4 o0, o1; unpack8(*(const u32x4*)(xb + off), o0, o1); o0 += acc[ai][bj][m][0]; o1 += acc[ai][bj][m][1];
-#pragma unroll
-                    for (int e = 0; e < 4; ++e) q += o0[e] * o0[e] + o1[e] * o1[e];
-                    *(u32x4*)(xb + off) = pack8(o0, o1); }
-            }
-            q += __shfl_xor(q, 16); q += __shfl_xor(q, 32);
-            if (fq == 0) fx_add(ss + row, q);
+        const int row0 = u.z * zrows + u.pm * 256 + wr * 64 + fr;
+#pragma unroll
+        for (int ai = 0; ai < 2; ++ai) {
+            u32x4 pre[4][2];
+#pragma unroll
+            for (int m = 0; m < 4; ++m) { const int row = row0 + ai * 128 + m * 16;
+                if (GLU) pre[m][0] = *(const u32x4*)(xb + (size_t)row * D + u.pn * 128 + wc * 32 + 8 * fq);
+                else {
+#pragma unroll
+                    for (int bj = 0; bj < 2; ++bj) pre[m][bj] = *(const u32x4*)(xb + (size_t)row * D + u.pn * 256 + bj * 128 + wc * 32 + 8 * fq); } }
+#pragma unroll
+            for (int m = 0; m < 4; ++m) for (int once_ = efence(); once_; once_ = 0) { const int row = row0 + ai * 128 + m * 16; float q = 0.f;
+                if (GLU) { const size_t off = (size_t)row * D + u.pn * 128 + wc * 32 + 8 * fq;
+                    f32x4 o0, o1; unpack8(pre[m][0], o0, o1);
+#pragma unroll
+                    for (int e = 0; e < 4; ++e) { o0[e] += acc[ai][0][m][0][e] * sigmoid_f(acc[ai][1][m][0][e]); o1[e] += acc[ai][0][m][1][e] * sigmoid_f(acc[ai][1][m][1][e]);
+                        q += o0[e] * o0[e] + o1[e] * o1[e]; }
+                    *(u32x4*)(xb + off) = pack8(o0, o1);
+                } else {
+#pragma unroll
+                    for (int bj = 0; bj < 2; ++bj) { const size_t off = (size_t)row * D + u.pn * 256 + bj * 128 + wc * 32 + 8 * fq;
+                        f32x4 o0, o1; unpack8(pre[m][bj], o0, o1); o0 += acc[ai][bj][m][0]; o1 += acc[ai][bj][m][1];
+#pragma unroll
+                        for (int e = 0; e < 4; ++e) q += o0[e] * o0[e] + o1[e] * o1[e];
+                        *(u32x4*)(xb + off) = pack8(o0, o1); }
+                }
+                q += __shfl_xor(q, 16); q += __shfl_xor(q, 32);
+                if (fq == 0) fx_add(ss + row, q);
+            }
         }
     }
 };
@@ -222,22 +237,35 @@
     bf16_t* O; int ldc, nz0; long sz0, sz1; const u64* ss; float scale;
     __device__ __forceinline__ void operator()(EPI_ARGS) const {
         bf16_t* base = O + (size_t)(u.z % nz0) * sz0 + (size_t)(u.z / nz0) * sz1; const int row0 = u.pm * 256 + wr * 64 + fr, col0 = u.pn * 256 + wc * 32 + 8 * fq;
-        ROWLOOP { const int row = row0 + ai * 128 + m * 16; const float rs = ss ? rsqrtf(fx_get(ss + row) * (1.0f / D) + EPS) * scale : scale;
+        float rs8[2][4];
+        if (ss) { LOAD_RS8(t8, ss, row0);
+#pragma unroll
+            for (int ai = 0; ai < 2; ++ai)
+#pragma unroll
+                for (int m = 0; m < 4; ++m) rs8[ai][m] = t8[ai][m] * scale; }
+        else {
+#pragma unroll
+            for (int ai = 0; ai < 2; ++ai)
+#pragma unroll
+                for (int m = 0; m < 4; ++m) rs8[ai][m] = scale; }
+        ROWLOOP { const int row = row0 + ai * 128 + m * 16; const float rs = rs8[ai][m];
 #pragma unroll
             for (int bj = 0; bj < 2; ++bj) *(u32x4*)(base + (size_t)row * ldc + col0 + bj * 128) = pack8(acc[ai][bj][m][0] * rs, acc[ai][bj][m][1] * rs); }
     }
 };
 struct EpiSoftmax {
-    bf16_t* P;
+    bf16_t* P; const u64* ss;
     __device__ __forceinline__ void operator()(EPI_ARGS) const {
         LAS float* X = (LAS float*)(lds + XCH_OFF); LAS float* Y = X + 1024;
-        ROWLOOP { const int r = ai * 128 + wr * 64 + m * 16 + fr; float mx = -3.0e38f;
+        const int grow0 = u.z * SEQ + u.pm * 256 + wr * 64 + fr;
+        LOAD_RS8(rs8, ss, grow0);
+        ROWLOOP { const int r = ai * 128 + wr * 64 + m * 16 + fr; const float sc = rs8[ai][m] * 0.0625f; float mx = -3.0e38f;
 #pragma unroll
             for (int bj = 0; bj < 2; ++bj)
 #pragma unroll
-                for (int n = 0; n < 2; ++n)
-#pragma unroll
-                    for (int e = 0; e < 4; ++e) mx = fmaxf(mx, acc[ai][bj][m][n][e]);
+                for (int n = 0; n < 2; ++n) { acc[ai][bj][m][n] = acc[ai][bj][m][n] * sc;
+#pragma unroll
+                    for (int e = 0; e < 4; ++e) mx = fmaxf(mx, acc[ai][bj][m][n][e]); }
             mx = fmaxf(mx, __shfl_xor(mx, 16)); mx = fmaxf(mx, __shfl_xor(mx, 32));
             if (fq == 0) X[r * 4 + wc] = mx; }
         asm volatile("s_waitcnt lgkmcnt(0)" ::: "memory"); __builtin_amdgcn_s_barrier(); asm volatile("" ::: "memory");
@@ -251,17 +279,17 @@
             s += __shfl_xor(s, 16); s += __shfl_xor(s, 32);
             if (fq == 0) Y[r * 4 + wc] = s; }
         asm volatile("s_waitcnt lgkmcnt(0)" ::: "memory"); __builtin_amdgcn_s_barrier(); asm volatile("" ::: "memory");
-        bf16_t* base = P + (size_t)u.z * SEQ * 256;
         ROWLOOP { const int r = ai * 128 + wr * 64 + m * 16 + fr; const f32x4 ys = *(const LAS f32x4*)(Y + r * 4); const float inv = 1.0f / ((ys[0] + ys[1]) + (ys[2] + ys[3]));
 #pragma unroll
-            for (int bj = 0; bj < 2; ++bj) *(u32x4*)(base + (size_t)(u.pm * 256 + r) * 256 + bj * 128 + wc * 32 + 8 * fq) = pack8(acc[ai][bj][m][0] * inv, acc[ai][bj][m][1] * inv); }
+            for (int bj = 0; bj < 2; ++bj) *(u32x4*)(P + (size_t)(u.z * SEQ + u.pm * 256 + r) * D + u.pn * 256 + bj * 128 + wc * 32 + 8 * fq) = pack8(acc[ai][bj][m][0] * inv, acc[ai][bj][m][1] * inv); }
     }
 };
 struct EpiFfn1 {
     const u64* ss; bf16_t* HM;
     __device__ __forceinline__ void operator()(EPI_ARGS) const {
         const int row0 = u.pm * 256 + wr * 64 + fr, col0 = u.pn * 128 + wc * 32 + 8 * fq;
-        ROWLOOP { const int row = row0 + ai * 128 + m * 16; const float rs = rsqrtf(fx_get(ss + row) * (1.0f / D) + EPS); f32x4 h0, h1;
+        LOAD_RS8(rs8, ss, row0);
+        ROWLOOP { const int row = row0 + ai * 128 + m * 16; const float rs = rs8[ai][m]; f32x4 h0, h1;
 #pragma unroll
             for (int e = 0; e < 4; ++e) { h0[e] = silu_f(acc[ai][0][m][0][e] * rs) * (acc[ai][1][m][0][e] * rs); h1[e] = silu_f(acc[ai][0][m][1][e] * rs) * (acc[ai][1][m][1][e] * rs); }
             *(u32x4*)(HM + (size_t)row * FH + col0) = pack8(h0, h1); }
@@ -271,7 +299,8 @@
     const u64* ss; bf16_t* AC;
     __device__ __forceinline__ void operator()(EPI_ARGS) const {
         const int row0 = u.pm * 256 + wr * 64 + fr;
-        ROWLOOP { const int row = row0 + ai * 128 + m * 16; const float rs = rsqrtf(fx_get(ss + row) * (1.0f / D) + EPS);
+        LOAD_RS8(rs8, ss, row0);
+        ROWLOOP { const int row = row0 + ai * 128 + m * 16; const float rs = rs8[ai][m];
 #pragma unroll
             for (int bj = 0; bj < 2; ++bj) { const int col = u.pn * 256 + bj * 128 + wc * 32 + 8 * fq;
                 *(u32x4*)(AC + (size_t)(col >> 4) * NCH * AK + (size_t)(row / SL) * AK + (row % SL) * 16 + (col & 8)) = pack8(acc[ai][bj][m][0] * rs, acc[ai][bj][m][1] * rs); } }
@@ -289,17 +318,26 @@
     const bf16_t* AC; const float* dsk; bf16_t* Y;
     __device__ __forceinline__ void operator()(EPI_ARGS) const {
         const int g = u.z, row0 = u.pm * 256 + wr * 64 + fr;
-        ROWLOOP { const int row = row0 + ai * 128 + m * 16;
-#pragma unroll
-            for (int bj = 0; bj < 2; ++bj) { const int col = u.pn * 256 + bj * 128 + wc * 32 + 8 * fq, k = col >> 4, ch = g * 16 + (col & 8);
-                const u32x4 uu = *(const u32x4*)(AC + (size_t)g * NCH * AK + (size_t)row * AK + col);
-                const f32x4 d0 = *(const f32x4*)(dsk + ch), d1 = *(const f32x4*)(dsk + ch + 4);
-                f32x4 y0 = acc[ai][bj][m][0], y1 = acc[ai][bj][m][1];
-                y0[0] += d0[0] * bflo(uu.x); y0[1] += d0[1] * bfhi(uu.x); y0[2] += d0[2] * bflo(uu.y); y0[3] += d0[3] * bfhi(uu.y);
-                y1[0] += d1[0] * bflo(uu.z); y1[1] += d1[1] * bfhi(uu.z); y1[2] += d1[2] * bflo(uu.w); y1[3] += d1[3] * bfhi(uu.w);
-#pragma unroll
-                for (int e = 0; e < 4; ++e) { y0[e] = gelu_f(y0[e]); y1[e] = gelu_f(y1[e]); }
-                *(u32x4*)(Y + (size_t)(row * SL + k) * 512 + ch) = pack8(y0, y1); } }
+        f32x4 dv[2][2];
+#pragma unroll
+        for (int bj = 0; bj < 2; ++bj) { const int ch = g * 16 + ((u.pn * 256 + bj * 128 + wc * 32 + 8 * fq) & 8); dv[bj][0] = *(const f32x4*)(dsk + ch); dv[bj][1] = *(const f32x4*)(dsk + ch + 4); }
+#pragma unroll
+        for (int ai = 0; ai < 2; ++ai) {
+            u32x4 pre[4][2];
+#pragma unroll
+            for (int m = 0; m < 4; ++m)
+#pragma unroll
+                for (int bj = 0; bj < 2; ++bj) pre[m][bj] = *(const u32x4*)(AC + (size_t)g * NCH * AK + (size_t)(row0 + ai * 128 + m * 16) * AK + u.pn * 256 + bj * 128 + wc * 32 + 8 * fq);
+#pragma unroll
+            for (int m = 0; m < 4; ++m) for (int once_ = efence(); once_; once_ = 0) { const int row = row0 + ai * 128 + m * 16;
+#pragma unroll
+                for (int bj = 0; bj < 2; ++bj) { const int col = u.pn * 256 + bj * 128 + wc * 32 + 8 * fq, k = col >> 4, ch = g * 16 + (col & 8);
+                    f32x4 u0, u1; unpack8(pre[m][bj], u0, u1);
+                    f32x4 y0 = acc[ai][bj][m][0] + dv[bj][0] * u0, y1 = acc[ai][bj][m][1] + dv[bj][1] * u1;
+#pragma unroll
+                    for (int e = 0; e < 4; ++e) { y0[e] = gelu_f(y0[e]); y1[e] = gelu_f(y1[e]); }
+                    *(u32x4*)(Y + (size_t)(row * SL + k) * 512 + ch) = pack8(y0, y1); } }
+        }
     }
 };
 }
@@ -365,14 +403,15 @@
     __syncthreads();
 }
 
+constexpr int NBF = 1;
 struct ConvP { const float* W; bf16_t* WT; const float* gain; int K, ldn, cs, nblk, mode, roff, r; };
 __device__ __forceinline__ void conv_load(const ConvP& p, float (&v)[32], int lane) {
-    const int kb = p.r / p.nblk, nb = p.r % p.nblk; const float* src = p.W + (size_t)(64 * kb + (lane >> 5)) * p.ldn + p.cs + 32 * nb + (lane & 31);
+    const int nkb = p.K / 64, kb = (p.r / NBF) % nkb, nb = (p.r / (NBF * nkb)) * NBF + p.r % NBF; const float* src = p.W + (size_t)(64 * kb + (lane >> 5)) * p.ldn + p.cs + 32 * nb + (lane & 31);
 #pragma unroll
     for (int i = 0; i < 32; ++i) v[i] = src[(size_t)(2 * i) * p.ldn];
 }
 __device__ __forceinline__ void conv_store(const ConvP& p, const float (&v)[32], LAS float* scr, int lane) {
-    const int kb = p.r / p.nblk, nb = p.r % p.nblk, k0 = 64 * kb, c0 = 32 * nb, c = lane & 7;
+    const int nkb = p.K / 64, kb = (p.r / NBF) % nkb, nb = (p.r / (NBF * nkb)) * NBF + p.r % NBF, k0 = 64 * kb, c0 = 32 * nb, c = lane & 7;
     f32x4 g0 = {1.f, 1.f, 1.f, 1.f}, g1 = g0;
     if (p.gain) { g0 = *(const f32x4*)(p.gain + k0 + 8 * c); g1 = *(const f32x4*)(p.gain + k0 + 8 * c + 4); }
 #pragma unroll
@@ -457,67 +496,83 @@
 __device__ __forceinline__ void gmlp_unit(int unit, LAS unsigned char* lds, const bf16_t* U, const bf16_t* V, const u64* vst, const bf16_t* GW, const float* gb, bf16_t* MIX, int tid) {
     const int g = unit & 3, t0 = (unit >> 2) * 128, lane = tid & 63, wid = tid >> 6;
     LAS bf16_t* vT = (LAS bf16_t*)lds;
+    const int il = lane & 15, kq = lane >> 4, i = wid * 16 + il;
+    u32x4 raw[4]; u64 st[4][2];
 #pragma unroll
     for (int e = 0; e < 4; ++e) { const int q = tid + 512 * e, j = q >> 4, c8 = (q & 15) * 8;
-        const u32x4 raw = *(const u32x4*)(V + (size_t)(t0 + j) * 512 + g * 128 + c8);
-        const float s = fx_get(vst + 2 * (t0 + j)), ss = fx_get(vst + 2 * (t0 + j) + 1), mean = s * (1.0f / 512.0f), var = ss * (1.0f / 512.0f) - mean * mean, rstd = rsqrtf(fmaxf(var, 0.f) + EPS);
-        float v[8] = {bflo(raw.x), bfhi(raw.x), bflo(raw.y), bfhi(raw.y), bflo(raw.z), bfhi(raw.z), bflo(raw.w), bfhi(raw.w)};
-#pragma unroll
-        for (int i = 0; i < 8; i += 2) { const unsigned pk = cvt_pk_bf16((v[i] - mean) * rstd, (v[i + 1] - mean) * rstd); vT[(c8 + i) * 136 + j] = (bf16_t)(pk & 0xffffu); vT[(c8 + i + 1) * 136 + j] = (bf16_t)(pk >> 16); } }
-    __syncthreads();
-    const int il = lane & 15, kq = lane >> 4, i = wid * 16 + il;
+        raw[e] = *(const u32x4*)(V + (size_t)(t0 + j) * 512 + g * 128 + c8); st[e][0] = vst[2 * (t0 + j)]; st[e][1] = vst[2 * (t0 + j) + 1]; }
     bf16x8 wf[4];
 #pragma unroll
     for (int ks = 0; ks < 4; ++ks) wf[ks] = *(const bf16x8*)(GW + (size_t)g * 16384 + (size_t)i * 128 + ks * 32 + kq * 8);
     const float bias = gb[g * 128 + i];
+    const size_t tok = (size_t)(t0 + i);
+    u32x2 uu[8];
+#pragma unroll
+    for (int nt = 0; nt < 8; ++nt) uu[nt] = *(const u32x2*)(U + tok * 512 + g * 128 + nt * 16 + kq * 4);
+#pragma unroll
+    for (int e = 0; e < 4; ++e) { const int q = tid + 512 * e, j = q >> 4, c8 = (q & 15) * 8;
+        const float s = (float)(long long)st[e][0] * (1.0f / 16777216.0f), ss = (float)(long long)st[e][1] * (1.0f / 16777216.0f), mean = s * (1.0f / 512.0f), var = ss * (1.0f / 512.0f) - mean * mean, rstd = rsqrtf(fmaxf(var, 0.f) + EPS);
+        const float v[8] = {bflo(raw[e].x), bfhi(raw[e].x), bflo(raw[e].y), bfhi(raw[e].y), bflo(raw[e].z), bfhi(raw[e].z), bflo(raw[e].w), bfhi(raw[e].w)};
+        const int jo = ((((j >> 3) ^ (c8 >> 3)) & 15) << 3) + (j & 7);
+#pragma unroll
+        for (int k = 0; k < 8; k += 2) { const unsigned pk = cvt_pk_bf16((v[k] - mean) * rstd, (v[k + 1] - mean) * rstd); vT[(c8 + k) * 136 + jo] = (bf16_t)(pk & 0xffffu); vT[(c8 + k + 1) * 136 + jo] = (bf16_t)(pk >> 16); } }
+    __syncthreads();
 #pragma unroll 2
-    for (int nt = 0; nt < 8; ++nt) { f32x4 a = {0.f, 0.f, 0.f, 0.f};
-#pragma unroll
-        for (int ks = 0; ks < 4; ++ks) { const bf16x8 vf = *(const LAS bf16x8*)(vT + (nt * 16 + il) * 136 + ks * 32 + kq * 8); a = __builtin_amdgcn_mfma_f32_16x16x32_bf16(vf, wf[ks], a, 0, 0, 0); }
-        const size_t tok = (size_t)(t0 + i); const int c = g * 128 + nt * 16 + kq * 4;
-        const u32x2 uu = *(const u32x2*)(U + tok * 512 + c);
-        u32x2 o; o.x = cvt_pk_bf16(bflo(uu.x) * (a[0] + bias), bfhi(uu.x) * (a[1] + bias)); o.y = cvt_pk_bf16(bflo(uu.y) * (a[2] + bias), bfhi(uu.y) * (a[3] + bias));
-        *(u32x2*)(MIX + tok * 1024 + c) = o; }
+    for (int nt = 0; nt < 8; ++nt) { f32x4 a = {0.f, 0.f, 0.f, 0.f}; const int c = nt * 16 + il;
+#pragma unroll
+        for (int ks = 0; ks < 4; ++ks) { const bf16x8 vf = *(const LAS bf16x8*)(vT + c * 136 + ((((ks * 4 + kq) ^ (c >> 3)) & 15) << 3)); a = __builtin_amdgcn_mfma_f32_16x16x32_bf16(vf, wf[ks], a, 0, 0, 0); }
+        u32x2 o; o.x = cvt_pk_bf16(bflo(uu[nt].x) * (a[0] + bias), bfhi(uu[nt].x) * (a[1] + bias)); o.y = cvt_pk_bf16(bflo(uu[nt].y) * (a[2] + bias), bfhi(uu[nt].y) * (a[3] + bias));
+        *(u32x2*)(MIX + tok * 1024 + g * 128 + nt * 16 + kq * 4) = o; }
     __syncthreads();
 }
-__device__ __forceinline__ void conv_unit(int unit, LAS unsigned char* lds, const bf16_t* H, const float* cw, const float* cb, const float* lng, const float* lnb, bf16_t* MIX, int tid) {
-    const int t0 = unit * 32, s0 = t0 % SEQ, lane = tid & 63, wid = tid >> 6;
+__device__ __forceinline__ void conv_units(int first, int stride, int nunits, LAS unsigned char* lds, const bf16_t* H, const float* cw, const float* cb, const float* lng, const float* lnb, bf16_t* MIX, int tid) {
+    if (first >= nunits) return;
+    const int lane = tid & 63, wid = tid >> 6;
     LAS bf16_t* hin = (LAS bf16_t*)lds;
     LAS float* cout = (LAS float*)(lds + 62 * 1024);
-    for (int q = tid; q < 62 * 64; q += 512) { const int r = q >> 6, c8 = (q & 63) * 8; u32x4 v = {0u, 0u, 0u, 0u};
-        if (s0 - 30 + r >= 0) v = *(const u32x4*)(H + (size_t)(t0 - 30 + r) * 512 + c8);
-        *(LAS u32x4*)(hin + r * 512 + c8) = v; }
     float w[31];
 #pragma unroll
     for (int k = 0; k < 31; ++k) w[k] = cw[k * 512 + tid];
     const float bias = cb[tid];
+    const f32x4 g0 = *(const f32x4*)(lng + lane * 8), g1 = *(const f32x4*)(lng + lane * 8 + 4), b0 = *(const f32x4*)(lnb + lane * 8), b1 = *(const f32x4*)(lnb + lane * 8 + 4);
+    u32x4 pre[8];
+#define CONV_PREFETCH(unit_) { const int t0_ = (unit_) * 32, s0_ = t0_ % SEQ; _Pragma("unroll") for (int e = 0; e < 8; ++e) { const int q = tid + 512 * e, r = q >> 6, c8 = (q & 63) * 8; \
+        u32x4 v_ = {0u, 0u, 0u, 0u}; if (q < 62 * 64 && s0_ - 30 + r >= 0) v_ = *(const u32x4*)(H + (size_t)(t0_ - 30 + r) * 512 + c8); pre[e] = v_; } }
+    CONV_PREFETCH(first);
+#pragma unroll 1
+    for (int unit = first; unit < nunits; unit += stride) {
+        const int t0 = unit * 32;
+#pragma unroll
+        for (int e = 0; e < 8; ++e) { const int q = tid + 512 * e; if (q < 62 * 64) *(LAS u32x4*)(hin + (q >> 6) * 512 + (q & 63) * 8) = pre[e]; }
+        if (unit + stride < nunits) CONV_PREFETCH(unit + stride);
+        __syncthreads();
+#pragma unroll 1
+        for (int tg = 0; tg < 4; ++tg) { float x[38];
+#pragma unroll
+            for (int r = 0; r < 38; ++r) x[r] = bf2f(hin[(tg * 8 + r) * 512 + tid]);
+#pragma unroll
+            for (int o = 0; o < 8; ++o) { float a = bias;
+#pragma unroll
+                for (int k = 0; k < 31; ++k) a += w[k] * x[o + k];
+                cout[(tg * 8 + o) * 516 + tid] = a; } }
+        __syncthreads();
+#pragma unroll 1
+        for (int tt = 0; tt < 4; ++tt) { const int row = wid * 4 + tt; const f32x4 v0 = *(const LAS f32x4*)(cout + row * 516 + lane * 8), v1 = *(const LAS f32x4*)(cout + row * 516 + lane * 8 + 4);
+            const float mean = wave_sum((v0[0] + v0[1]) + (v0[2] + v0[3]) + (v1[0] + v1[1]) + (v1[2] + v1[3])) * (1.0f / 512.0f);
+            const f32x4 d0 = v0 - mean, d1 = v1 - mean;
+            const float var = wave_sum((d0[0] * d0[0] + d0[1] * d0[1]) + (d0[2] * d0[2] + d0[3] * d0[3]) + (d1[0] * d1[0] + d1[1] * d1[1]) + (d1[2] * d1[2] + d1[3] * d1[3])) * (1.0f / 512.0f);
+            const float rstd = rsqrtf(var + EPS);
+            f32x4 y0 = d0 * rstd * g0 + b0, y1 = d1 * rstd * g1 + b1;
+#pragma unroll
+            for (int e = 0; e < 4; ++e) { y0[e] = silu_f(y0[e]); y1[e] = silu_f(y1[e]); }
+            *(u32x4*)(MIX + (size_t)(t0 + row) * 1024 + 512 + lane * 8) = pack8(y0, y1); }
+    }
     __syncthreads();
-#pragma unroll 1
-    for (int tg = 0; tg < 4; ++tg) { float x[38];
-#pragma unroll
-        for (int r = 0; r < 38; ++r) x[r] = bf2f(hin[(tg * 8 + r) * 512 + tid]);
-#pragma unroll
-        for (int o = 0; o < 8; ++o) { float a = bias;
-#pragma unroll
-            for (int k = 0; k < 31; ++k) a += w[k] * x[o + k];
-            cout[(tg * 8 + o) * 516 + tid] = a; } }
-    __syncthreads();
-#pragma unroll 1
-    for (int tt = 0; tt < 4; ++tt) { const int row = wid * 4 + tt; const f32x4 v0 = *(const LAS f32x4*)(cout + row * 516 + lane * 8), v1 = *(const LAS f32x4*)(cout + row * 516 + lane * 8 + 4);
-        const float mean = wave_sum((v0[0] + v0[1]) + (v0[2] + v0[3]) + (v1[0] + v1[1]) + (v1[2] + v1[3])) * (1.0f / 512.0f);
-        const f32x4 d0 = v0 - mean, d1 = v1 - mean;
-        const float var = wave_sum((d0[0] * d0[0] + d0[1] * d0[1]) + (d0[2] * d0[2] + d0[3] * d0[3]) + (d1[0] * d1[0] + d1[1] * d1[1]) + (d1[2] * d1[2] + d1[3] * d1[3])) * (1.0f / 512.0f);
-        const float rstd = rsqrtf(var + EPS);
-        const f32x4 g0 = *(const f32x4*)(lng + lane * 8), g1 = *(const f32x4*)(lng + lane * 8 + 4), b0 = *(const f32x4*)(lnb + lane * 8), b1 = *(const f32x4*)(lnb + lane * 8 + 4);
-        f32x4 y0 = d0 * rstd * g0 + b0, y1 = d1 * rstd * g1 + b1;
-#pragma unroll
-        for (int e = 0; e < 4; ++e) { y0[e] = silu_f(y0[e]); y1[e] = silu_f(y1[e]); }
-        *(u32x4*)(MIX + (size_t)(t0 + row) * 1024 + 512 + lane * 8) = pack8(y0, y1); }
-    __syncthreads();
+#undef CONV_PREFETCH
 }
 
 struct Args { const float* in[33]; float* out; unsigned char* ws; int ph_lo, ph_hi; };
-constexpr int NPHASE = 27;
+constexpr int NPHASE = 28;
 
 typedef const __attribute__((address_space(4))) Args* KArgP;
 __device__ __forceinline__ KArgP fresh_args() { KArgP p = (KArgP)__builtin_amdgcn_kernarg_segment_ptr(); asm volatile("" : "+s"(p)); return p; }
@@ -552,11 +607,11 @@
 #define LOCALS KArgP ap = fresh_args(); unsigned char* ws = ap->ws; float* out = ap->out; const float* x_in = ap->in[0]; \
     int tid_ = threadIdx.x, G_ = gridDim.x, bx_ = blockIdx.x; asm volatile("" : "+v"(tid_), "+s"(G_), "+s"(bx_)); \
     const int tid = tid_, lane = tid & 63, wave = __builtin_amdgcn_readfirstlane(tid >> 6), G = G_, bx = bx_, gw = bx * 8 + wave, NGW = G * 8; \
-    bf16_t* XB = (bf16_t*)(ws + WS_XB); u64* SS = (u64*)(ws + WS_SS); u64* VST = (u64*)(ws + WS_VST); bf16_t* QO = (bf16_t*)(ws + WS_QO); bf16_t* Pb = (bf16_t*)(ws + WS_P); \
-    bf16_t* HM = (bf16_t*)(ws + WS_HM); bf16_t* MEMN = (bf16_t*)(ws + WS_MEMN); bf16_t* KL = (bf16_t*)(ws + WS_KL); bf16_t* VT = (bf16_t*)(ws + WS_VT); \
+    bf16_t* XB = (bf16_t*)(ws + WS_XB); u64* SS = (u64*)(ws + WS_SS); u64* VST = (u64*)(ws + WS_VST); bf16_t* QO = (bf16_t*)(ws + WS_QO); \
+    bf16_t* HM = (bf16_t*)(ws + WS_HM); bf16_t* MEMN = (bf16_t*)(ws + WS_MEMN); bf16_t* KL = (bf16_t*)(ws + WS_KL); bf16_t* VL = (bf16_t*)(ws + WS_VL); \
     bf16_t* U = (bf16_t*)(ws + WS_U); bf16_t* V = (bf16_t*)(ws + WS_V); bf16_t* H = (bf16_t*)(ws + WS_H); bf16_t* MIX = (bf16_t*)(ws + WS_MIX); \
     bf16_t* AC = (bf16_t*)(ws + WS_ACOMB); float* XL = (float*)(ws + WS_XLOC); bf16_t* Y = (bf16_t*)(ws + WS_Y); u64* SSa = SS + (size_t)(3 * l) * T; \
-    (void)out; (void)x_in; (void)lane; (void)gw; (void)NGW; (void)XB; (void)VST; (void)QO; (void)Pb; (void)HM; (void)MEMN; (void)KL; (void)VT; (void)U; (void)V; (void)H; (void)MIX; (void)AC; (void)XL; (void)Y; (void)SSa; (void)wave;
+    (void)out; (void)x_in; (void)lane; (void)gw; (void)NGW; (void)XB; (void)VST; (void)QO; (void)HM; (void)MEMN; (void)KL; (void)VL; (void)U; (void)V; (void)H; (void)MIX; (void)AC; (void)XL; (void)Y; (void)SSa; (void)wave;
 
     PHASE(0, 0) { const int l = 0; LOCALS
         { f32x4* z = (f32x4*)(SS + T); const int n4 = 7 * T * 2 / 4; for (int i = bx * 512 + tid; i < n4; i += G * 512) z[i] = (f32x4){0.f, 0.f, 0.f, 0.f};
@@ -573,14 +628,13 @@
             CONVJOB(ap->in[21], 512, 2048, 0, 1024, ws + WS_WOOUT, 1, 0, nullptr); \
             CONVJOB(ap->in[21], 512, 2048, 1024, 1024, ws + WS_WOOUT, 2, 0, nullptr); \
             _Pragma("unroll") for (int l2 = 0; l2 < 2; ++l2) { \
-                CONVJOB(ap->in[24] + (size_t)l2 * D * D, 1024, 1024, 0, 1024, ws + WS_WQ + l2 * WSQ_L, 0, 0, ap->in[22] + l2 * D); \
                 CONVJOB(ap->in[25] + (size_t)l2 * D * D, 1024, 1024, 0, 1024, ws + WS_WK + l2 * WSQ_L, 0, 0, ap->in[23] + l2 * D); \
                 CONVJOB(ap->in[26] + (size_t)l2 * D * D, 1024, 1024, 0, 1024, ws + WS_WV + l2 * WSQ_L, 0, 0, ap->in[23] + l2 * D); \
                 CONVJOB(ap->in[27] + (size_t)l2 * D * D, 1024, 1024, 0, 1024, ws + WS_WO + l2 * WSQ_L, 0, 0, nullptr); \
                 CONVJOB(ap->in[29] + (size_t)l2 * D * FH, 1024, FH, 0, FH, ws + WS_WGU + l2 * WGU_L, 1, 0, ap->in[28] + l2 * D); \
                 CONVJOB(ap->in[30] + (size_t)l2 * D * FH, 1024, FH, 0, FH, ws + WS_WGU + l2 * WGU_L, 2, 0, ap->in[28] + l2 * D); \
                 CONVJOB(ap->in[31] + (size_t)l2 * FH * D, FH, 1024, 0, 1024, ws + WS_WD + l2 * WD_L, 0, 0, nullptr); } }
-        constexpr int NITEMS = 512 + 256 + 256 + 512 + 256 + 256 + 256 + 2 * (4 * 512 + 3 * 1408);
+        constexpr int NITEMS = 512 + 256 + 256 + 512 + 256 + 256 + 256 + 2 * (3 * 512 + 3 * 1408);
         for (int it = gw; it < NITEMS; it += 4 * NGW) {
             ConvP c0{}, c1{}, c2{}, c3{}; float v0[32], v1[32], v2[32], v3[32];
             const bool h1 = it + NGW < NITEMS, h2 = it + 2 * NGW < NITEMS, h3 = it + 3 * NGW < NITEMS;
@@ -597,6 +651,9 @@
           if (bx < nb5) { const int NW5 = nb5 * 8;
               for (int m = gw * 4; m < T; m += NW5 * 4) rows_to_bf16<false, 4>(x_in + (size_t)m * D, XB + (size_t)m * D, SS + m, lane);
               for (int m = gw * 4; m < MT; m += NW5 * 4) rows_to_bf16<true, 4>(ap->in[1] + (size_t)m * D, MEMN + (size_t)m * D, nullptr, lane); } }
+        for (int i = bx * 512 + tid; i < 2 * D * D / 8; i += G * 512) { const int l2 = i / (D * D / 8), e = (i % (D * D / 8)) * 8, k = e >> 10; const float gk = ap->in[22][l2 * D + k];
+            const f32x4 a = *(const f32x4*)(ap->in[24] + (size_t)l2 * D * D + e), b = *(const f32x4*)(ap->in[24] + (size_t)l2 * D * D + e + 4);
+            *(u32x4*)((bf16_t*)(ws + WS_WQ) + (size_t)l2 * D * D + e) = pack8(a * gk, b * gk); }
         { bf16_t* GW = (bf16_t*)(ws + WS_GW); const float* w = ap->in[4];
           for (int i = bx * 512 + tid; i < 4 * 128 * 128 / 2; i += G * 512) { const int e = 2 * i, ii = (e >> 7) & 127, jj = e & 127; const bool keep = (jj >> 6) <= (ii >> 6);
               ((unsigned*)GW)[i] = keep ? cvt_pk_bf16(w[e], w[e + 1]) : 0u; } }
@@ -608,13 +665,23 @@
     PHASE(1, 1) { const int l = 0; LOCALS
         { pg8::Gemm g{MEMN, (const bf16_t*)(ws + WS_WK), D, D, D, 2, 0, 0, (long)D * D, 0}; pg8::Sched S; S.init(MT / 256, D / 256, 2, G, bx);
           pg8::EpiStore E{KL, D, 2, (long)MT * D, 0, nullptr, 1.0f}; pg8::gemm_phase<MK_ALIGN>(lds, g, S, E, tid); }
-        { pg8::Gemm g{(const bf16_t*)(ws + WS_WV), MEMN, D, D, D, 2, (long)D * D, 0, 0, 0}; pg8::Sched S; S.init(D / 256, MT / 256, 2, G, (bx + G / 2) % G);
-          pg8::EpiStore E{VT, MT, 2, (long)D * MT, 0, nullptr, 1.0f}; pg8::gemm_phase<MK_ALIGN>(lds, g, S, E, tid); }
+        { pg8::Gemm g{MEMN, (const bf16_t*)(ws + WS_WV), D, D, D, 2, 0, 0, (long)D * D, 0}; pg8::Sched S; S.init(MT / 256, D / 256, 2, G, (bx + G / 2) % G);
+          pg8::EpiStore E{VL, D, 2, (long)MT * D, 0, nullptr, 1.0f}; pg8::gemm_phase<MK_ALIGN>(lds, g, S, E, tid); }
         SEAM(1);
+    }
+    PHASE(17, 2) { const int l = 0; LOCALS
+#pragma unroll 1
+        for (int l2 = 0; l2 < 2; ++l2) {
+            { pg8::Gemm g{KL + (size_t)l2 * MT * D, (const bf16_t*)(ws + WS_WQ) + (size_t)l2 * D * D, D, D, 256, 4, 256, 256L * D, 256, 0}; pg8::Sched S; S.init(1, 4, 32, G, bx);
+              pg8::EpiStore E{(bf16_t*)(ws + WS_WQK) + (size_t)l2 * 8 * D * D, D, 4, 256L * D, (long)D * D, nullptr, 1.0f}; pg8::gemm_phase<MK_ALIGN>(lds, g, S, E, tid); }
+            { pg8::Gemm g{(const bf16_t*)(ws + WS_WO) + (size_t)l2 * D * D, VL + (size_t)l2 * MT * D, D, D, 256, 4, 256, 0, 256, 256L * D}; pg8::Sched S; S.init(4, 1, 32, G, (bx + G / 2) % G);
+              pg8::EpiStore E{(bf16_t*)(ws + WS_WVO) + (size_t)l2 * 8 * D * D, D, 4, 256, (long)D * D, nullptr, 1.0f}; pg8::gemm_phase<MK_ALIGN>(lds, g, S, E, tid); }
+        }
+        SEAM(2);
     }
 #pragma unroll 1
     for (int l = 0; l < 2; ++l) {
-        const int pb = 2 + 12 * l;
+        const int pb = 3 + 12 * l;
         if (l == 0) {
             PHASE(2, pb + 0) { LOCALS
                 pg8::Gemm g{XB, (const bf16_t*)(ws + WS_WIN0), D, D, D, 1, 0, 0, 0, 0}; pg8::Sched S; S.init(T / 256, 2048 / 256, 1, G, bx);
@@ -622,15 +689,13 @@
                 SEAM(pb + 0);
             }
             PHASE(3, pb + 1) { LOCALS
-                for (int i = bx; i < 2048; i += G) {
-                    if (i < 1024) gmlp_unit(i, lds, U, V, VST, (const bf16_t*)(ws + WS_GW), ap->in[5], MIX, tid);
-                    else conv_unit(i - 1024, lds, H, ap->in[6], ap->in[7], ap->in[8], ap->in[9], MIX, tid);
-                }
+                for (int i = bx; i < 1024; i += G) gmlp_unit(i, lds, U, V, VST, (const bf16_t*)(ws + WS_GW), ap->in[5], MIX, tid);
+                conv_units(bx, G, 1024, lds, H, ap->in[6], ap->in[7], ap->in[8], ap->in[9], MIX, tid);
                 SEAM(pb + 1);
             }
             PHASE(4, pb + 2) { LOCALS
                 pg8::Gemm g{MIX, (const bf16_t*)(ws + WS_WOUT0), D, D, D, 1, 0, 0, 0, 0}; pg8::Sched S; S.init(T / 256, D / 256, 1, G, bx);
-                pg8::EpiRes<false> E{XB, SSa + T}; pg8::gemm_phase<MK_ALIGN>(lds, g, S, E, tid);
+                pg8::EpiRes<false> E{XB, SSa + T, 0}; pg8::gemm_phase<MK_ALIGN>(lds, g, S, E, tid);
                 SEAM(pb + 2);
             }
         } else {
@@ -669,29 +734,19 @@
             }
             PHASE(9, pb + 4) { LOCALS
                 pg8::Gemm g{Y, (const bf16_t*)(ws + WS_WOOUT), 512, 512, 512, 1, 0, 0, 0, 0}; pg8::Sched S; S.init(T / 256, 2048 / 256, 1, G, bx);
-                pg8::EpiRes<true> E{XB, SSa + T}; pg8::gemm_phase<MK_ALIGN>(lds, g, S, E, tid);
+                pg8::EpiRes<true> E{XB, SSa + T, 0}; pg8::gemm_phase<MK_ALIGN>(lds, g, S, E, tid);
                 SEAM(pb + 4);
             }
         }
         PHASE(10, pb + 5) { LOCALS
-            pg8::Gemm g{XB, (const bf16_t*)(ws + WS_WQ + l * WSQ_L), D, D, D, 1, 0, 0, 0, 0}; pg8::Sched S; S.init(T / 256, D / 256, 1, G, bx);
-            pg8::EpiStore E{QO, D, 1, 0, 0, SSa + T, 0.0625f}; pg8::gemm_phase<MK_ALIGN>(lds, g, S, E, tid);
+            pg8::Gemm g{XB, (const bf16_t*)(ws + WS_WQK) + (size_t)l * 8 * D * D, D, D, D, 8, (long)SEQ * D, 0, (long)D * D, 0}; pg8::Sched S; S.init(SEQ / 256, D / 256, 8, G, bx);
+            pg8::EpiSoftmax E{QO, SSa + T}; pg8::gemm_phase<true>(lds, g, S, E, tid);
             SEAM(pb + 5);
         }
-        PHASE(11, pb + 6) { LOCALS
-            pg8::Gemm g{QO, KL + (size_t)l * MT * D, D, D, 256, 4, 256, (long)SEQ * D, 256, 256L * D}; pg8::Sched S; S.init(SEQ / 256, 1, 32, G, bx);
-            pg8::EpiSoftmax E{Pb}; pg8::gemm_phase<true>(lds, g, S, E, tid);
+        PHASE(13, pb + 6) { LOCALS
+            pg8::Gemm g{QO, (const bf16_t*)(ws + WS_WVO) + (size_t)l * 8 * D * D, D, D, D, 8, (long)SEQ * D, 0, (long)D * D, 0}; pg8::Sched S; S.init(SEQ / 256, D / 256, 8, G, bx);
+            pg8::EpiRes<false> E{XB, SSa + 2 * T, SEQ}; pg8::gemm_phase<MK_ALIGN>(lds, g, S, E, tid);
             SEAM(pb + 6);
-        }
-        PHASE(12, pb + 7) { LOCALS
-            pg8::Gemm g{Pb, VT + (size_t)l * D * MT, 256, MT, 256, 4, (long)SEQ * 256, 4L * SEQ * 256, 256L * MT, 256}; pg8::Sched S; S.init(SEQ / 256, 1, 32, G, bx);
-            pg8::EpiStore E{QO, D, 4, 256, (long)SEQ * D, nullptr, 1.0f}; pg8::gemm_phase<MK_ALIGN>(lds, g, S, E, tid);
-            SEAM(pb + 7);
-        }
-        PHASE(13, pb + 8) { LOCALS
-            pg8::Gemm g{QO, (const bf16_t*)(ws + WS_WO + l * WSQ_L), D, D, D, 1, 0, 0, 0, 0}; pg8::Sched S; S.init(T / 256, D / 256, 1, G, bx);
-            pg8::EpiRes<false> E{XB, SSa + 2 * T}; pg8::gemm_phase<MK_ALIGN>(lds, g, S, E, tid);
-            SEAM(pb + 8);
         }
         PHASE(14, pb + 9) { LOCALS
             pg8::Gemm g{XB, (const bf16_t*)(ws + WS_WGU + l * WGU_L), D, D, D, 1, 0, 0, 0, 0}; pg8::Sched S; S.init(T / 256, 2 * FH / 256, 1, G, bx);
@@ -700,11 +755,11 @@
         }
         PHASE(15, pb + 10) { LOCALS
             pg8::Gemm g{HM, (const bf16_t*)(ws + WS_WD + l * WD_L), FH, FH, FH, 1, 0, 0, 0, 0}; pg8::Sched S; S.init(T / 256, D / 256, 1, G, bx);
-            pg8::EpiRes<false> E{XB, SSa + 3 * T}; pg8::gemm_phase<MK_ALIGN>(lds, g, S, E, tid);
+            pg8::EpiRes<false> E{XB, SSa + 3 * T, 0}; pg8::gemm_phase<MK_ALIGN>(lds, g, S, E, tid);
             SEAM(pb + 10);
         }
     }
-    PHASE(16, 26) { const int l = 0; LOCALS
+    PHASE(16, 27) { const int l = 0; LOCALS
         const u64* ssf = SS + (size_t)6 * T; const float* gf = ap->in[32];
         const f32x4 ga = *(const f32x4*)(gf + 8 * lane), gb = *(const f32x4*)(gf + 8 * lane + 4), gc = *(const f32x4*)(gf + 512 + 8 * lane), gd = *(const f32x4*)(gf + 512 + 8 * lane + 4);
         for (int m = gw * 4; m < T; m += NGW * 4) { u32x4 v[4][2]; float rs[4];
@@ -737,7 +792,7 @@
 #endif
 #if MK_MULTI
     for (int p = 0; p < NPHASE; ++p) {
-        if (p == 5 || p == 6 || p == 13 || p == 25) continue;
+        if (p == 6 || p == 7 || p == 10 || p == 11 || p == 14 || p == 22 || p == 23 || p == 26) continue;
         a.ph_lo = p; a.ph_hi = p + 1; void* kargs[] = {&a};
         hipError_t e = hipLaunchCooperativeKernel((const void*)trunk_fwd, dim3(grid), dim3(512), kargs, LDS_BYTES, stream);
         if (e != hipSuccess) { fprintf(stderr, "kernel_launch: launch of phase %d failed: %s\n", p, hipGetErrorString(e)); break; }
```

Result: faster. 2.033 ms (-6.0%).
